# Kernel tuning notes

Hardware: AMD Instinct MI355X
Metric: run time of the kernel (lower is better)

## Reference

```python
import math
import jax
import jax.numpy as jnp
from jax import lax

D_MODEL = 2048
BATCH = 2
SEQ = 4096
DEPTH = 4

GRID_W = 64
CTX_LEN = 256
N_MIXERS = 4
NORM_EPS = 1e-6
D_FF = 4 * D_MODEL
N_ADA = 6
FNO_GROUPS = 4
GMLP_CHUNK = 128
GMLP_HEADS = 16
GMLP_WIDTH = D_MODEL
DIFF_HEADS = 8
DIFF_HEAD_DIM = D_MODEL // DIFF_HEADS // 2
DIFF_BLOCK_Q = 128
ROPE_THETA = 10000.0
GLA_HEADS = 4
GLA_DK = D_MODEL // 2
GLA_DV = D_MODEL
GLA_DK_HEAD = GLA_DK // GLA_HEADS
GLA_DV_HEAD = GLA_DV // GLA_HEADS
GLA_GATE_RANK = 16
GLA_TAU = 16.0
GLA_CHUNK = 64
GLA_IN = 2 * GLA_DK + 2 * GLA_DV + 2 * GLA_GATE_RANK


def _layer_count(kind):
    return len(range(kind, DEPTH, N_MIXERS))


def _rmsnorm(x, g, eps=NORM_EPS):
    xf = x.astype(jnp.float32)
    y = xf * lax.rsqrt(jnp.mean(xf * xf, axis=-1, keepdims=True) + eps)
    return (y * g.astype(jnp.float32)).astype(x.dtype)


def _layernorm(x, g, b, eps=1e-5):
    xf = x.astype(jnp.float32)
    mu = jnp.mean(xf, axis=-1, keepdims=True)
    xc = xf - mu
    var = jnp.mean(xc * xc, axis=-1, keepdims=True)
    return (xc * lax.rsqrt(var + eps) * g.astype(jnp.float32) + b.astype(jnp.float32)).astype(x.dtype)


def _modulate(x, g, shift, scale):
    return _rmsnorm(x, g) * (1 + scale) + shift


def _sq_relu_mlp(h, w_in, w_out):
    return jnp.square(jax.nn.relu(h @ w_in)) @ w_out


def fourier_mix(h, w_out):
    b, n, d = h.shape
    hg = h.astype(jnp.float32).reshape(b, n, FNO_GROUPS, d // FNO_GROUPS)
    f = jnp.fft.fftn(hg, axes=(1, 3), norm='ortho').real
    return f.reshape(b, n, d).astype(h.dtype) @ w_out


def chunk_gmlp(h, w_in, ln_g, ln_b, w_s, b_s, w_out):
    b, n, _ = h.shape
    z = jax.nn.gelu(h @ w_in, approximate=False)
    u, v = jnp.split(z, 2, axis=-1)
    v = _layernorm(v, ln_g, ln_b)
    vc = v.reshape(b, n // GMLP_CHUNK, GMLP_CHUNK, GMLP_HEADS, GMLP_WIDTH // GMLP_HEADS)
    s = jnp.einsum('hpq,bcqhe->bcphe', w_s, vc) + b_s.T[:, :, None]
    return (u * s.reshape(b, n, GMLP_WIDTH)) @ w_out


def _axial_rope(n, head_dim):
    rows = n // GRID_W
    row = jnp.broadcast_to(jnp.arange(rows)[:, None], (rows, GRID_W)).reshape(-1).astype(jnp.float32)
    col = jnp.broadcast_to(jnp.arange(GRID_W)[None, :], (rows, GRID_W)).reshape(-1).astype(jnp.float32)
    n_freq = head_dim // 4
    inv = ROPE_THETA ** (-jnp.arange(n_freq, dtype=jnp.float32) / n_freq)
    ang = jnp.concatenate([row[:, None] * inv, col[:, None] * inv], axis=-1)
    return jnp.cos(ang), jnp.sin(ang)


def _apply_rope(x, cos, sin):
    x1, x2 = jnp.split(x, 2, axis=-1)
    cos = cos.astype(x.dtype)
    sin = sin.astype(x.dtype)
    return jnp.concatenate([x1 * cos - x2 * sin, x1 * sin + x2 * cos], axis=-1)


def diff_attention(hx, hc, w_in, lam_vecs, subln_g, w_out, lam_init):
    b, n, d = hx.shape
    nh, hd = DIFF_HEADS, DIFF_HEAD_DIM

    def qkv(h):
        l = h.shape[1]
        q, k, v = jnp.split(h @ w_in, 3, axis=-1)
        q = q.reshape(b, l, nh, 2, hd).transpose(0, 2, 3, 1, 4)
        k = k.reshape(b, l, nh, 2, hd).transpose(0, 2, 3, 1, 4)
        v = v.reshape(b, l, nh, 2 * hd).transpose(0, 2, 1, 3)
        return q, k, v

    qx, kx, vx = qkv(hx)
    qc, kc, vc = qkv(hc)
    cos, sin = _axial_rope(n, hd)
    qx = _apply_rope(qx, cos, sin)
    kx = _apply_rope(kx, cos, sin)
    lam = (jnp.exp(jnp.sum(lam_vecs[0].astype(jnp.float32) * lam_vecs[1].astype(jnp.float32)))
           - jnp.exp(jnp.sum(lam_vecs[2].astype(jnp.float32) * lam_vecs[3].astype(jnp.float32)))
           + lam_init)
    scale = hd ** -0.5

    def attend(q, k, v):
        s = jnp.einsum('bhcqd,bhckd->bhcqk', q, k, preferred_element_type=jnp.float32) * scale
        p = jax.nn.softmax(s, axis=-1)
        a = p[:, :, 0] - lam * p[:, :, 1]
        return jnp.einsum('bhqk,bhkv->bhqv', a.astype(v.dtype), v)

    oc = attend(qc, kc, vc)
    k_all = jnp.concatenate([kx, kc], axis=3)
    v_all = jnp.concatenate([vx, vc], axis=2)
    nb = n // DIFF_BLOCK_Q
    q_blocks = jnp.moveaxis(qx.reshape(b, nh, 2, nb, DIFF_BLOCK_Q, hd), 3, 0)
    ox = lax.map(lambda qb: attend(qb, k_all, v_all), q_blocks)
    ox = jnp.moveaxis(ox, 0, 2).reshape(b, nh, n, 2 * hd)

    def finish(o):
        o = _rmsnorm(o, subln_g) * (1 - lam_init)
        return o.transpose(0, 2, 1, 3).reshape(b, o.shape[2], d) @ w_out

    return finish(ox), finish(oc)


def _gla_scan(q, k, v, g, s0):
    b, nh, l, _ = q.shape
    nc = l // GLA_CHUNK
    mask = jnp.tril(jnp.ones((GLA_CHUNK, GLA_CHUNK), dtype=bool))

    def to_chunks(t):
        return jnp.moveaxis(t.reshape(b, nh, nc, GLA_CHUNK, t.shape[-1]), 2, 0)

    def step(s, inp):
        qc, kc, vc, gc = inp
        bcum = jnp.cumsum(gc, axis=-2)
        blast = bcum[..., -1:, :]
        q_dec = qc * jnp.exp(bcum)
        k_inv = kc * jnp.exp(-bcum)
        k_tail = kc * jnp.exp(blast - bcum)
        att = jnp.where(mask, jnp.einsum('bhtd,bhsd->bhts', q_dec, k_inv), 0.0)
        o = jnp.einsum('bhtd,bhdv->bhtv', q_dec, s) + jnp.einsum('bhts,bhsv->bhtv', att, vc)
        s_new = jnp.exp(blast)[..., 0, :, None] * s + jnp.einsum('bhsd,bhsv->bhdv', k_tail, vc)
        return s_new, o

    s_final, o = lax.scan(step, s0, (to_chunks(q), to_chunks(k), to_chunks(v), to_chunks(g)))
    return jnp.moveaxis(o, 0, 2).reshape(b, nh, l, v.shape[-1]), s_final


def _gla_final_state(k, v, g):
    bcum = jnp.cumsum(g, axis=2)
    return jnp.einsum('bhsd,bhsv->bhdv', k * jnp.exp(bcum[:, :, -1:] - bcum), v)


def gla_mix(hx, hc, w_in, w_gate_up, b_gate, norm_g, w_out, need_ctx_out):
    b = hx.shape[0]
    splits = [GLA_DK, 2 * GLA_DK, 2 * GLA_DK + GLA_DV, 2 * GLA_DK + 2 * GLA_DV,
              2 * GLA_DK + 2 * GLA_DV + GLA_GATE_RANK]

    def project(h):
        l = h.shape[1]

        def heads(t, e):
            return t.reshape(b, l, GLA_HEADS, e).transpose(0, 2, 1, 3).astype(jnp.float32)

        q, k, v, r, gd_f, gd_b = jnp.split(h @ w_in, splits, axis=-1)

        def log_gate(gd, j):
            z = (gd @ w_gate_up[j] + b_gate[j]).astype(jnp.float32)
            return heads(jax.nn.log_sigmoid(z) / GLA_TAU, GLA_DK_HEAD)

        q = heads(q, GLA_DK_HEAD) * (GLA_DK_HEAD ** -0.5)
        return q, heads(k, GLA_DK_HEAD), heads(v, GLA_DV_HEAD), r, log_gate(gd_f, 0), log_gate(gd_b, 1)

    def flip(t):
        return jnp.flip(t, axis=2)

    def finish(o, r):
        o = _rmsnorm(o.astype(r.dtype), norm_g)
        l = o.shape[2]
        o = o.transpose(0, 2, 1, 3).reshape(b, l, GLA_DV)
        return (o * jax.nn.silu(r)) @ w_out

    qx, kx, vx, rx, gfx, gbx = project(hx)
    qc, kc, vc, rc, gfc, gbc = project(hc)
    zeros = jnp.zeros((b, GLA_HEADS, GLA_DK_HEAD, GLA_DV_HEAD), jnp.float32)
    if need_ctx_out:
        oc_f, sc_f = _gla_scan(qc, kc, vc, gfc, zeros)
        oc_b, sc_b = _gla_scan(flip(qc), flip(kc), flip(vc), flip(gbc), zeros)
        oc = finish(oc_f + flip(oc_b), rc)
    else:
        sc_f = _gla_final_state(kc, vc, gfc)
        sc_b = _gla_final_state(flip(kc), flip(vc), flip(gbc))
        oc = None
    ox_f, _ = _gla_scan(qx, kx, vx, gfx, sc_f)
    ox_b, _ = _gla_scan(flip(qx), flip(kx), flip(vx), flip(gbx), sc_b)
    return finish(ox_f + flip(ox_b), rx), oc


def setup_inputs(seed: int = 0) -> dict:
    key = jax.random.key(seed)
    keys = iter(jax.random.split(key, 32))
    f32 = jnp.float32
    d = D_MODEL

    def nrm(shape, scale):
        return jax.random.normal(next(keys), shape, f32) * scale

    def gain(shape):
        return 1.0 + 0.05 * jax.random.normal(next(keys), shape, f32)

    n_a, n_b, n_c, n_d = (_layer_count(m) for m in range(N_MIXERS))
    return {
        'x': nrm((BATCH, SEQ, d), 1.0),
        'c': nrm((BATCH, d), 1.0),
        'ctx': nrm((BATCH, CTX_LEN, d), 1.0),
        'c_ctx': nrm((d,), 1.0),
        'w_ada': nrm((DEPTH, d, N_ADA * d), 0.5 * d ** -0.5),
        'b_ada': nrm((DEPTH, N_ADA * d), 0.02),
        'g_norm_mix': gain((DEPTH, d)),
        'g_norm_ffn': gain((DEPTH, d)),
        'w_ffn_in': nrm((DEPTH, d, D_FF), d ** -0.5),
        'w_ffn_out': nrm((DEPTH, D_FF, d), D_FF ** -0.5),
        'g_final': gain((d,)),
        'fno_w_out': nrm((n_a, d, d), d ** -0.5),
        'gmlp_w_in': nrm((n_b, d, 2 * GMLP_WIDTH), d ** -0.5),
        'gmlp_ln_g': gain((n_b, GMLP_WIDTH)),
        'gmlp_ln_b': nrm((n_b, GMLP_WIDTH), 0.02),
        'gmlp_w_s': nrm((n_b, GMLP_HEADS, GMLP_CHUNK, GMLP_CHUNK), GMLP_CHUNK ** -0.5),
        'gmlp_b_s': gain((n_b, GMLP_HEADS, GMLP_CHUNK)),
        'gmlp_w_out': nrm((n_b, GMLP_WIDTH, d), GMLP_WIDTH ** -0.5),
        'diff_w_in': nrm((n_c, d, 3 * d), d ** -0.5),
        'diff_lambda': nrm((n_c, 4, DIFF_HEAD_DIM), 0.1),
        'diff_subln_g': gain((n_c, 2 * DIFF_HEAD_DIM)),
        'diff_w_out': nrm((n_c, d, d), d ** -0.5),
        'gla_w_in': nrm((n_d, d, GLA_IN), d ** -0.5),
        'gla_w_gate_up': nrm((n_d, 2, GLA_GATE_RANK, GLA_DK), GLA_GATE_RANK ** -0.5),
        'gla_b_gate': nrm((n_d, 2, GLA_DK), 0.1),
        'gla_norm_g': gain((n_d, GLA_DV_HEAD)),
        'gla_w_out': nrm((n_d, GLA_DV, d), GLA_DV ** -0.5),
    }


def reference(x, c, ctx, c_ctx, w_ada, b_ada, g_norm_mix, g_norm_ffn, w_ffn_in, w_ffn_out, g_final,
              fno_w_out, gmlp_w_in, gmlp_ln_g, gmlp_ln_b, gmlp_w_s, gmlp_b_s, gmlp_w_out,
              diff_w_in, diff_lambda, diff_subln_g, diff_w_out,
              gla_w_in, gla_w_gate_up, gla_b_gate, gla_norm_g, gla_w_out):
    silu_c = jax.nn.silu(c)
    silu_cc = jax.nn.silu(c_ctx)
    for i in range(DEPTH):
        kind, j = i % N_MIXERS, i // N_MIXERS
        last = i == DEPTH - 1
        mod_x = (silu_c @ w_ada[i] + b_ada[i])[:, None, :]
        mod_c = silu_cc @ w_ada[i] + b_ada[i]
        sh1, sc1, ga1, sh2, sc2, ga2 = jnp.split(mod_x, N_ADA, axis=-1)
        ch1, cs1, cg1, ch2, cs2, cg2 = jnp.split(mod_c, N_ADA, axis=-1)
        hx = _modulate(x, g_norm_mix[i], sh1, sc1)
        hc = _modulate(ctx, g_norm_mix[i], ch1, cs1)
        if kind == 0:
            ox, oc = fourier_mix(hx, fno_w_out[j]), fourier_mix(hc, fno_w_out[j])
        elif kind == 1:
            gp = (gmlp_w_in[j], gmlp_ln_g[j], gmlp_ln_b[j], gmlp_w_s[j], gmlp_b_s[j], gmlp_w_out[j])
            ox, oc = chunk_gmlp(hx, *gp), chunk_gmlp(hc, *gp)
        elif kind == 2:
            lam_init = 0.8 - 0.6 * math.exp(-0.3 * i)
            ox, oc = diff_attention(hx, hc, diff_w_in[j], diff_lambda[j], diff_subln_g[j],
                                    diff_w_out[j], lam_init)
        else:
            ox, oc = gla_mix(hx, hc, gla_w_in[j], gla_w_gate_up[j], gla_b_gate[j], gla_norm_g[j],
                             gla_w_out[j], not last)
        x = x + ga1 * ox
        x = x + ga2 * _sq_relu_mlp(_modulate(x, g_norm_ffn[i], sh2, sc2), w_ffn_in[i], w_ffn_out[i])
        if not last:
            ctx = ctx + cg1 * oc
            ctx = ctx + cg2 * _sq_relu_mlp(_modulate(ctx, g_norm_ffn[i], ch2, cs2), w_ffn_in[i], w_ffn_out[i])
    return _rmsnorm(x, g_final)
```

## Files before the change

### kernel.hip

```cpp
#include <hip/hip_runtime.h>
#include <math.h>
#include <stdio.h>
#include <stdint.h>
constexpr int D = 2048, BATCH = 2, SEQ = 4096, CTX = 256, RB = SEQ + CTX, M = BATCH * RB, DFF = 8192;
constexpr int NMOD = 6 * D;
#define LAS __attribute__((address_space(3)))
#define GAS __attribute__((address_space(1)))
typedef unsigned short bf16_t;
typedef short bf16x8 __attribute__((ext_vector_type(8)));
typedef float f32x4 __attribute__((ext_vector_type(4)));
typedef float f32x2 __attribute__((ext_vector_type(2)));
typedef float f32x16 __attribute__((ext_vector_type(16)));
typedef unsigned u32x4 __attribute__((ext_vector_type(4)));
typedef unsigned u32x2 __attribute__((ext_vector_type(2)));
typedef short s16x4 __attribute__((ext_vector_type(4)));

__device__ __forceinline__ unsigned cvt_pk_bf16(float lo, float hi) { unsigned r; asm volatile("v_cvt_pk_bf16_f32 %0, %1, %2" : "=v"(r) : "v"(lo), "v"(hi)); return r; }
__device__ __forceinline__ float bf2f(unsigned short h) { return __uint_as_float((unsigned)h << 16); }
__device__ __forceinline__ float bflo(unsigned w) { return __uint_as_float(w << 16); }
__device__ __forceinline__ float bfhi(unsigned w) { return __uint_as_float(w & 0xffff0000u); }
#define LDS_WAIT() asm volatile("s_waitcnt lgkmcnt(0)" ::: "memory")
#define VM_WAIT() asm volatile("s_waitcnt vmcnt(0)" ::: "memory")

__device__ __forceinline__ int mrow_of_tile(int pm) { const int b = pm >= 17 ? 1 : 0; const int t = pm - 17 * b; return t == 16 ? 2 : b; }

namespace pg8 {
constexpr int BM = 256, BK = 64, HALF = 128, HTB = HALF * BK * 2, STAGE_BYTES = 8 * HTB, NXCD = 8, WGM = 8;
__host__ __device__ __forceinline__ int lds_byte(int r, int c) { const int st = (r >> 4) * 2 + (c >> 5), rr = r & 15, cc = c & 31, ob = rr * 64 + cc * 2; return st * 1024 + (ob ^ (((ob >> 9) & 1) << 5)); }
__host__ __device__ __forceinline__ void stage_rc(int b, int& R, int& C) { const int st = b / 1024, sb = b % 1024, swz = sb ^ (((sb >> 9) & 1) << 5); R = (st >> 1) * 16 + swz / 64; C = (st & 1) * 32 + (swz % 64) / 2; }
__host__ __device__ __forceinline__ int perm32(int rho) { const int n = rho >> 4, i = rho & 15; return 8 * (i >> 2) + 4 * n + (i & 3); }

struct Unit { int pm, pn, z; size_t aoff, boff; };
struct Gemm { const bf16_t* A; const bf16_t* Bt; int lda, ldb, K; };

__device__ __forceinline__ bool static_tile(int i, int G, int c, int nM, int nN, int& pm, int& pn) {
    const int nwg = nM * nN; const long L = (long)i * G + c; if (L >= nwg) return false;
    int wgid = (int)L; { const int q = nwg / NXCD, r = nwg % NXCD, xcd = wgid % NXCD, off = wgid / NXCD; wgid = (xcd < r ? xcd * (q + 1) : r * (q + 1) + (xcd - r) * q) + off; }
    const int nig = WGM * nN, gid = wgid / nig, fm = gid * WGM, gsz = (nM - fm) < WGM ? (nM - fm) : WGM;
    pm = fm + ((wgid % nig) % gsz); pn = (wgid % nig) / gsz; return true;
}
struct Sched2D {
    int nM, nN, G, c, lda, ldb, skip_ctx;
    __device__ __forceinline__ bool next(int i, Unit& u) const {
        int pm, pn; if (!static_tile(i, G, c, nM, nN, pm, pn)) return false;
        if (skip_ctx) pm += (pm >= 16) ? 1 : 0;
        u.pm = pm; u.pn = pn; u.z = 0; u.aoff = (size_t)pm * BM * lda * 2; u.boff = (size_t)pn * BM * ldb * 2; return true;
    }
};

template <class Epi, class Sched, bool ALIGN_EPI>
__device__ __forceinline__ void gemm_phase(LAS unsigned char* lds, const Gemm g, const Sched& S, const Epi& E) {
    const int tid = threadIdx.x, wid = __builtin_amdgcn_readfirstlane(tid >> 6), lane = tid & 63, wr = wid >> 2, wc = wid & 3, fr = lane & 15, fq = lane >> 4;
    const int nt = g.K / BK;
    unsigned voffA[2], voffB[2];
#pragma unroll
    for (int i = 0; i < 2; ++i) { int R, C; stage_rc(tid * 16 + i * 8192, R, C); const int Rb = Epi::PERM ? ((R & ~31) + perm32(R & 31)) : R;
        voffA[i] = (unsigned)(R * g.lda + C) * 2u; voffB[i] = (unsigned)(Rb * g.ldb + C) * 2u; }
    const size_t kstep = (size_t)(BK * 2);
    const size_t hstepA = (size_t)HALF * g.lda * 2, hstepB = (size_t)HALF * g.ldb * 2;
    const unsigned ldsw = (unsigned)wid * 1024u;
    const int aoff = lds_byte(wr * 64 + fr, fq * 8), boff = lds_byte(wc * 32 + fr, fq * 8);
#define PG8_SA(b, h) (((b) * 2 + (h)) * HTB)
#define PG8_SB(b, h) ((4 + (b) * 2 + (h)) * HTB)
#define PG8_STAGE(bufoff, gbase, voff) do { _Pragma("unroll") for (int _i = 0; _i < 2; ++_i) \
        __builtin_amdgcn_global_load_lds((const unsigned*)((const char*)(gbase) + (voff)[_i]), (LAS unsigned*)(lds + (bufoff) + ldsw + _i * 8192), 16, 0, 0); } while (0)
#define PG8_LDA(dst, b, h) do { _Pragma("unroll") for (int m = 0; m < 4; ++m) _Pragma("unroll") for (int k = 0; k < 2; ++k) dst[m][k] = *(const LAS bf16x8*)(lds + PG8_SA(b, h) + aoff + m * 2048 + k * 1024); } while (0)
#define PG8_LDB(dst, b, h) do { _Pragma("unroll") for (int n = 0; n < 2; ++n) _Pragma("unroll") for (int k = 0; k < 2; ++k) dst[n][k] = *(const LAS bf16x8*)(lds + PG8_SB(b, h) + boff + n * 2048 + k * 1024); } while (0)
#define PG8_MMA(ai, bj, At, Bt) do { __builtin_amdgcn_s_setprio(1); _Pragma("unroll") for (int m = 0; m < 4; ++m) _Pragma("unroll") for (int n = 0; n < 2; ++n) _Pragma("unroll") for (int k = 0; k < 2; ++k) \
        acc[ai][bj][m][n] = __builtin_amdgcn_mfma_f32_16x16x32_bf16(Bt[n][k], At[m][k], acc[ai][bj][m][n], 0, 0, 0); __builtin_amdgcn_s_setprio(0); } while (0)
#define PG8_WAIT_V(n) asm volatile("s_waitcnt vmcnt(" #n ")" ::: "memory")
#define PG8_WAIT_L(n) asm volatile("s_waitcnt lgkmcnt(" #n ")" ::: "memory")
#define PG8_BAR __builtin_amdgcn_s_barrier()
#define PG8_SCHED __builtin_amdgcn_sched_barrier(0)
    Unit cur, nxt; int ui = 0;
    if (!S.next(0, cur)) return;
    f32x4 acc[2][2][4][2];
#pragma unroll
    for (int a = 0; a < 2; ++a)
#pragma unroll
        for (int b = 0; b < 2; ++b)
#pragma unroll
            for (int m = 0; m < 4; ++m)
#pragma unroll
                for (int n = 0; n < 2; ++n) acc[a][b][m][n] = (f32x4){0.f, 0.f, 0.f, 0.f};
    bf16x8 At[4][2], B0[2][2], B1[2][2];
    const char* cA = (const char*)g.A + cur.aoff; const char* cB = (const char*)g.Bt + cur.boff;
    PG8_STAGE(PG8_SB(0, 0), cB, voffB); PG8_STAGE(PG8_SB(0, 1), cB + hstepB, voffB); PG8_STAGE(PG8_SA(0, 0), cA, voffA); PG8_STAGE(PG8_SA(0, 1), cA + hstepA, voffA);
    if (wr == 1) PG8_BAR;
    PG8_WAIT_V(2); PG8_BAR;
    PG8_STAGE(PG8_SB(1, 0), cB + kstep, voffB); PG8_STAGE(PG8_SA(1, 0), cA + kstep, voffA); PG8_STAGE(PG8_SB(1, 1), cB + hstepB + kstep, voffB);
    PG8_WAIT_V(6); PG8_BAR;
    for (;;) {
        const bool has_next = S.next(ui + 1, nxt);
        const char* nA = has_next ? (const char*)g.A + nxt.aoff : cA; const char* nB = has_next ? (const char*)g.Bt + nxt.boff : cB;
        for (int t = 0; t < nt; t += 2) {
            const bool last = (t == nt - 2);
            const char* a1 = cA + (size_t)(t + 1) * kstep;
            const char* a2 = last ? nA : cA + (size_t)(t + 2) * kstep; const char* b2 = last ? nB : cB + (size_t)(t + 2) * kstep;
            const char* a3 = a2 + kstep; const char* b3 = b2 + kstep;
            PG8_LDB(B0, 0, 0); PG8_LDB(B1, 0, 1); PG8_SCHED; PG8_LDA(At, 0, 0); PG8_STAGE(PG8_SA(1, 1), a1 + hstepA, voffA);
            PG8_WAIT_V(8); PG8_WAIT_L(0); PG8_BAR; PG8_MMA(0, 0, At, B0); PG8_MMA(0, 1, At, B1); PG8_BAR; PG8_SCHED;
            PG8_LDA(At, 0, 1); PG8_STAGE(PG8_SB(0, 0), b2, voffB); PG8_STAGE(PG8_SB(0, 1), b2 + hstepB, voffB); PG8_STAGE(PG8_SA(0, 0), a2, voffA);
            PG8_WAIT_V(8); PG8_WAIT_L(0); PG8_BAR; PG8_MMA(1, 0, At, B0); PG8_MMA(1, 1, At, B1); PG8_BAR; PG8_SCHED;
            PG8_LDB(B0, 1, 0); PG8_LDB(B1, 1, 1); PG8_SCHED; PG8_LDA(At, 1, 0); PG8_STAGE(PG8_SA(0, 1), a2 + hstepA, voffA);
            PG8_WAIT_V(8); PG8_WAIT_L(0); PG8_BAR; PG8_MMA(0, 0, At, B0); PG8_MMA(0, 1, At, B1); PG8_BAR; PG8_SCHED;
            PG8_LDA(At, 1, 1); PG8_STAGE(PG8_SB(1, 0), b3, voffB); PG8_STAGE(PG8_SB(1, 1), b3 + hstepB, voffB); PG8_STAGE(PG8_SA(1, 0), a3, voffA);
            PG8_WAIT_V(8); PG8_WAIT_L(0); PG8_BAR; PG8_MMA(1, 0, At, B0); PG8_MMA(1, 1, At, B1); PG8_BAR; PG8_SCHED;
        }
        if constexpr (ALIGN_EPI) { if (wr == 0) PG8_BAR; }
        E(acc, cur, wr, wc, fr, fq);
        if (!has_next) break;
#pragma unroll
        for (int a = 0; a < 2; ++a)
#pragma unroll
            for (int b = 0; b < 2; ++b)
#pragma unroll
                for (int m = 0; m < 4; ++m)
#pragma unroll
                    for (int n = 0; n < 2; ++n) acc[a][b][m][n] = (f32x4){0.f, 0.f, 0.f, 0.f};
        cur = nxt; cA = nA; cB = nB; ++ui;
        if constexpr (ALIGN_EPI) { if (wr == 1) PG8_BAR; }
    }
    PG8_WAIT_V(0);
    if constexpr (!ALIGN_EPI) { if (wr == 0) PG8_BAR; }
    PG8_BAR;
#undef PG8_SA
#undef PG8_SB
#undef PG8_STAGE
#undef PG8_LDA
#undef PG8_LDB
#undef PG8_MMA
#undef PG8_WAIT_V
#undef PG8_WAIT_L
#undef PG8_BAR
#undef PG8_SCHED
}

__device__ __forceinline__ f32x2 gelu_pk(f32x2 v) {
    const f32x2 av = __builtin_elementwise_abs(v), d = av * 0.2316418882f + 1.0f;
    f32x2 t; t.x = __builtin_amdgcn_rcpf(d.x); t.y = __builtin_amdgcn_rcpf(d.y);
    f32x2 q = t * 0.5307027145f + (-0.7265760135f); q = q * t + 0.7107068705f; q = q * t + (-0.142248368f); q = q * t + 0.127414796f; q = q * t;
    const f32x2 s = (v * v) * (-0.72134752044f);
    f32x2 e; e.x = __builtin_amdgcn_exp2f(s.x); e.y = __builtin_amdgcn_exp2f(s.y);
    const f32x2 m = v * (q * e), r = v - m;
    f32x2 o; o.x = v.x < 0.f ? m.x : r.x; o.y = v.y < 0.f ? m.y : r.y; return o;
}
template <int ACT> struct EpiBf16 {
    static constexpr bool PERM = true;
    bf16_t* O; int ldc; float scale;
    __device__ __forceinline__ void operator()(const f32x4 (&acc)[2][2][4][2], const Unit& u, int wr, int wc, int fr, int fq) const {
        const int row0 = u.pm * BM + wr * 64 + fr, col0 = u.pn * BM + wc * 32 + 8 * fq;
#pragma unroll
        for (int ai = 0; ai < 2; ++ai)
#pragma unroll
            for (int m = 0; m < 4; ++m) { bf16_t* rowp = O + (size_t)(row0 + ai * HALF + m * 16) * ldc + col0;
#pragma unroll
                for (int bj = 0; bj < 2; ++bj) { f32x4 v0 = acc[ai][bj][m][0], v1 = acc[ai][bj][m][1];
                    if (ACT == 2) { v0 = __builtin_elementwise_max(v0, (f32x4){0.f, 0.f, 0.f, 0.f}); v1 = __builtin_elementwise_max(v1, (f32x4){0.f, 0.f, 0.f, 0.f}); v0 = v0 * v0; v1 = v1 * v1; }
                    else { v0 = v0 * scale; v1 = v1 * scale; }
                    u32x4 w; w.x = cvt_pk_bf16(v0[0], v0[1]); w.y = cvt_pk_bf16(v0[2], v0[3]); w.z = cvt_pk_bf16(v1[0], v1[1]); w.w = cvt_pk_bf16(v1[2], v1[3]);
                    *(u32x4*)(rowp + bj * HALF) = w; } }
    }
};
struct EpiResid {
    static constexpr bool PERM = false;
    float* X; const float* gate;
    __device__ __forceinline__ void operator()(const f32x4 (&acc)[2][2][4][2], const Unit& u, int wr, int wc, int fr, int fq) const {
        const int row0 = u.pm * BM + wr * 64 + fr, col0 = u.pn * BM + wc * 32 + 4 * fq;
        const float* gp = gate + (size_t)mrow_of_tile(u.pm) * NMOD + col0;
        f32x4 gv[2][2];
#pragma unroll
        for (int bj = 0; bj < 2; ++bj)
#pragma unroll
            for (int n = 0; n < 2; ++n) gv[bj][n] = *(const f32x4*)(gp + bj * HALF + n * 16);
#pragma unroll
        for (int ai = 0; ai < 2; ++ai)
#pragma unroll
            for (int m = 0; m < 4; ++m) { float* rowp = X + (size_t)(row0 + ai * HALF + m * 16) * D + col0;
#pragma unroll
                for (int bj = 0; bj < 2; ++bj)
#pragma unroll
                    for (int n = 0; n < 2; ++n) { f32x4* p = (f32x4*)(rowp + bj * HALF + n * 16); *p = *p + gv[bj][n] * acc[ai][bj][m][n]; } }
    }
};

template <bool STATS> struct EpiGeluStats {
    static constexpr bool PERM = true;
    bf16_t* O; int ldc; float* stats;
    __device__ __forceinline__ void operator()(const f32x4 (&acc)[2][2][4][2], const Unit& u, int wr, int wc, int fr, int fq) const {
        const int row0 = u.pm * BM + wr * 64 + fr, col0 = u.pn * BM + wc * 32 + 8 * fq;
        const bool st = STATS && (u.pn >= 8);
#pragma unroll
        for (int ai = 0; ai < 2; ++ai)
#pragma unroll
            for (int m = 0; m < 4; ++m) { const int row = row0 + ai * HALF + m * 16; bf16_t* rowp = O + (size_t)row * ldc + col0; float s = 0.f, q = 0.f;
#pragma unroll
                for (int bj = 0; bj < 2; ++bj) { f32x4 v0 = acc[ai][bj][m][0], v1 = acc[ai][bj][m][1];
                    f32x2 a = gelu_pk((f32x2){v0[0], v0[1]}), b = gelu_pk((f32x2){v0[2], v0[3]}), c = gelu_pk((f32x2){v1[0], v1[1]}), d = gelu_pk((f32x2){v1[2], v1[3]});
                    s += (a.x + a.y) + (b.x + b.y) + (c.x + c.y) + (d.x + d.y);
                    q += (a.x * a.x + a.y * a.y) + (b.x * b.x + b.y * b.y) + (c.x * c.x + c.y * c.y) + (d.x * d.x + d.y * d.y);
                    u32x4 w; w.x = cvt_pk_bf16(a.x, a.y); w.y = cvt_pk_bf16(b.x, b.y); w.z = cvt_pk_bf16(c.x, c.y); w.w = cvt_pk_bf16(d.x, d.y);
                    *(u32x4*)(rowp + bj * HALF) = w; }
                if (st) { s += __shfl_xor(s, 16); s += __shfl_xor(s, 32); q += __shfl_xor(q, 16); q += __shfl_xor(q, 32);
                    if (fq == 0) *(f32x2*)(stats + (((size_t)row * 8 + (u.pn - 8)) * 4 + wc) * 2) = (f32x2){s, q}; } }
    }
};
struct SchedChan {
    int G, c;
    __device__ __forceinline__ bool next(int i, Unit& u) const {
        const int L = i * G + c; if (L >= 544) return false;
        int b, g, pm, pn, ctx;
        if (L < 512) { ctx = 0; pn = L & 15; pm = (L >> 4) & 3; g = (L >> 6) & 3; b = L >> 8; }
        else { const int r = L - 512; ctx = 1; pn = 0; pm = r & 3; g = (r >> 2) & 3; b = r >> 4; }
        u.pm = pm; u.pn = pn; u.z = b | (g << 1) | (ctx << 3);
        u.aoff = (size_t)pm * BM * 512 * 2;
        u.boff = ((size_t)(b * RB + (ctx ? SEQ : pn * BM)) * D + g * 512) * 2;
        return true;
    }
};
struct EpiChan {
    static constexpr bool PERM = true;
    bf16_t* PB; bf16_t* PBc;
    __device__ __forceinline__ void operator()(const f32x4 (&acc)[2][2][4][2], const Unit& u, int wr, int wc, int fr, int fq) const {
        const int b = u.z & 1, g = (u.z >> 1) & 3, ctx = u.z >> 3;
        const int ldc = ctx ? 512 : 8192;
        bf16_t* base = (ctx ? PBc + (size_t)b * 2048 * 512 : PB + (size_t)b * 2048 * 8192) + (size_t)(g * 512 + (u.pm & 1) * 256) * ldc + (u.pm >> 1) * (ctx ? 256 : 4096) + u.pn * BM;
        const int row0 = wr * 64 + fr, col0 = wc * 32 + 8 * fq;
#pragma unroll
        for (int ai = 0; ai < 2; ++ai)
#pragma unroll
            for (int m = 0; m < 4; ++m) { bf16_t* rowp = base + (size_t)(row0 + ai * HALF + m * 16) * ldc + col0;
#pragma unroll
                for (int bj = 0; bj < 2; ++bj) { const f32x4 v0 = acc[ai][bj][m][0], v1 = acc[ai][bj][m][1];
                    u32x4 w; w.x = cvt_pk_bf16(v0[0], v0[1]); w.y = cvt_pk_bf16(v0[2], v0[3]); w.z = cvt_pk_bf16(v1[0], v1[1]); w.w = cvt_pk_bf16(v1[2], v1[3]);
                    *(u32x4*)(rowp + bj * HALF) = w; } }
    }
};
struct SchedPosL {
    int G, c;
    __device__ __forceinline__ bool next(int i, Unit& u) const {
        int pm, pn; if (!static_tile(i, G, c, 32, 8, pm, pn)) return false;
        const int b = pm >> 4; pm &= 15;
        u.pm = b * 17 + pm; u.pn = pn; u.z = b; u.aoff = (size_t)pm * BM * 8192 * 2; u.boff = ((size_t)b * 2048 + pn * BM) * 8192 * 2; return true;
    }
};
struct SchedPosC {
    int G, c;
    __device__ __forceinline__ bool next(int i, Unit& u) const {
        const int L = i * G + (G - 1 - c); if (L >= 16) return false;
        const int b = L >> 3, pn = L & 7;
        u.pm = b * 17 + 16; u.pn = pn; u.z = b; u.aoff = 0; u.boff = ((size_t)b * 2048 + pn * BM) * 512 * 2; return true;
    }
};

struct EpiQKV {
    static constexpr bool PERM = true;
    bf16_t* O; const float* rope;
    __device__ __forceinline__ void operator()(const f32x4 (&acc)[2][2][4][2], const Unit& u, int wr, int wc, int fr, int fq) const {
        const int rloc = wr * 64 + fr, col0 = u.pn * BM + wc * 32 + 8 * fq;
        const int mr = mrow_of_tile(u.pm); const bool dorope = (u.pn < 16) && (mr != 2);
        const int b = u.pm >= 17 ? 1 : 0, t0 = (u.pm - 17 * b) * BM; const int i0 = wc * 16 + 4 * fq;
#pragma unroll
        for (int ai = 0; ai < 2; ++ai)
#pragma unroll
            for (int m = 0; m < 4; ++m) { const int rl = rloc + ai * HALF + m * 16; bf16_t* rowp = O + (size_t)(u.pm * BM + rl) * 6144 + col0;
                f32x4 cs = {1.f, 1.f, 1.f, 1.f}, sn = {0.f, 0.f, 0.f, 0.f};
                if (dorope) { const int pos = t0 + rl; cs = *(const f32x4*)(rope + (size_t)pos * 64 + i0); sn = *(const f32x4*)(rope + (size_t)4096 * 64 + (size_t)pos * 64 + i0); }
#pragma unroll
                for (int bj = 0; bj < 2; ++bj) { const f32x4 v0 = acc[ai][bj][m][0], v1 = acc[ai][bj][m][1];
                    const float e0 = v0[0] * cs[0] - v0[1] * sn[0], o0 = v0[0] * sn[0] + v0[1] * cs[0];
                    const float e1 = v0[2] * cs[1] - v0[3] * sn[1], o1 = v0[2] * sn[1] + v0[3] * cs[1];
                    const float e2 = v1[0] * cs[2] - v1[1] * sn[2], o2 = v1[0] * sn[2] + v1[1] * cs[2];
                    const float e3 = v1[2] * cs[3] - v1[3] * sn[3], o3 = v1[2] * sn[3] + v1[3] * cs[3];
                    u32x4 w; w.x = cvt_pk_bf16(e0, o0); w.y = cvt_pk_bf16(e1, o1); w.z = cvt_pk_bf16(e2, o2); w.w = cvt_pk_bf16(e3, o3);
                    *(u32x4*)(rowp + bj * HALF) = w; } }
    }
};

struct EpiGla {
    static constexpr bool PERM = true;
    bf16_t* O; float* GD;
    __device__ __forceinline__ void operator()(const f32x4 (&acc)[2][2][4][2], const Unit& u, int wr, int wc, int fr, int fq) const {
        const int row0 = u.pm * BM + wr * 64 + fr, col0 = u.pn * BM + wc * 32 + 8 * fq;
        const bool gd = (u.pn == 24) && (wc == 0);
#pragma unroll
        for (int ai = 0; ai < 2; ++ai)
#pragma unroll
            for (int m = 0; m < 4; ++m) { const int row = row0 + ai * HALF + m * 16; bf16_t* rowp = O + (size_t)row * 6400 + col0;
#pragma unroll
                for (int bj = 0; bj < 2; ++bj) { const f32x4 v0 = acc[ai][bj][m][0], v1 = acc[ai][bj][m][1];
                    u32x4 w; w.x = cvt_pk_bf16(v0[0], v0[1]); w.y = cvt_pk_bf16(v0[2], v0[3]); w.z = cvt_pk_bf16(v1[0], v1[1]); w.w = cvt_pk_bf16(v1[2], v1[3]);
                    *(u32x4*)(rowp + bj * HALF) = w;
                    if (bj == 0 && gd) { *(f32x4*)(GD + (size_t)row * 32 + 8 * fq) = v0; *(f32x4*)(GD + (size_t)row * 32 + 8 * fq + 4) = v1; } } }
    }
};
}

#define XB_TMO      128
#define XB_XCNT(j)  (256  + 64 * (j))
#define XB_XSUB(j)  (1280 + 64 * (j))
#define XB_XGEN(j)  (2304 + 64 * (j))
#define XB_TOP      3328
#define XB_TOPGEN   3392
#define XCD_BAR_WORDS 3456
#define XB_SPIN_CAP (1u << 18)
__device__ __forceinline__ unsigned xb_ld(unsigned* p)              { return __hip_atomic_load(p, __ATOMIC_RELAXED, __HIP_MEMORY_SCOPE_AGENT); }
__device__ __forceinline__ unsigned xb_add(unsigned* p, unsigned v) { return __hip_atomic_fetch_add(p, v, __ATOMIC_RELAXED, __HIP_MEMORY_SCOPE_AGENT); }
__device__ __forceinline__ unsigned xb_xcc_id() { return (unsigned)__builtin_amdgcn_s_getreg((3 << 11) | 20) & 0xFu; }
#define XB_SPIN(cond, bar) do { unsigned _sp = 0; while (cond) { __builtin_amdgcn_s_sleep(1); \
    if ((++_sp & 255u) == 0u) { if (xb_ld(&(bar)[XB_TMO])) break; if (_sp > XB_SPIN_CAP) { atomicAdd(&(bar)[XB_TMO], 1u); break; } } } } while (0)
struct XcdBarrier { unsigned* bar; unsigned x; volatile LAS unsigned* st; };
__device__ __forceinline__ XcdBarrier xcd_barrier_post(unsigned* bar, volatile LAS unsigned* st) {
    XcdBarrier b; b.bar = bar; b.x = xb_xcc_id(); b.st = st;
    if (threadIdx.x == 0) (void)xb_add(&bar[XB_XCNT(b.x)], 1u);
    return b;
}
__device__ __forceinline__ void xcd_barrier_complete(unsigned* bar, unsigned x, unsigned& nloc, unsigned& nx) {
    const unsigned G = gridDim.x * gridDim.y * gridDim.z;
    unsigned sum, cnt, mine, sp = 0u;
    for (;;) {
        sum = 0u; cnt = 0u; mine = 0u;
#pragma unroll
        for (unsigned j = 0; j < 16; ++j) { const unsigned c = xb_ld(&bar[XB_XCNT(j)]); sum += c; cnt += (c > 0u) ? 1u : 0u; mine = (j == x) ? c : mine; }
        if (sum == G) break;
        __builtin_amdgcn_s_sleep(1);
        if ((++sp & 255u) == 0u) { if (xb_ld(&bar[XB_TMO])) break; if (sp > XB_SPIN_CAP) { atomicAdd(&bar[XB_TMO], 1u); break; } }
    }
    nloc = mine > 0u ? mine : 1u; nx = cnt > 0u ? cnt : 1u;
}
__device__ __forceinline__ void xcd_barrier(const XcdBarrier& b) {
    asm volatile("s_waitcnt vmcnt(0)" ::: "memory");
    __syncthreads();
    if (threadIdx.x == 0) {
        unsigned* bar = b.bar;
        __builtin_amdgcn_s_waitcnt(0);
        unsigned nloc = b.st[0], nx = b.st[1];
        if (nloc == 0u) { xcd_barrier_complete(bar, b.x, nloc, nx); b.st[0] = nloc; b.st[1] = nx; }
        const unsigned old = xb_add(&bar[XB_XSUB(b.x)], 1u);
        const unsigned gen = old / nloc;
        if (old + 1u == (gen + 1u) * nloc) {
            __builtin_amdgcn_fence(__ATOMIC_RELEASE, "agent");
            asm volatile("s_waitcnt vmcnt(0)" ::: "memory");
            const unsigned og = xb_add(&bar[XB_TOP], 1u);
            const unsigned tg = og / nx;
            if (og + 1u == (tg + 1u) * nx) xb_add(&bar[XB_TOPGEN], 1u);
            else XB_SPIN(xb_ld(&bar[XB_TOPGEN]) == tg, bar);
            __builtin_amdgcn_fence(__ATOMIC_ACQUIRE, "agent");
            xb_add(&bar[XB_XGEN(b.x)], 1u);
            asm volatile("s_waitcnt vmcnt(0)" ::: "memory");
        } else {
            XB_SPIN(xb_ld(&bar[XB_XGEN(b.x)]) == gen, bar);
            __builtin_amdgcn_fence(__ATOMIC_ACQUIRE, "agent");
            asm volatile("s_waitcnt vmcnt(0)" ::: "memory");
        }
    }
    __syncthreads();
}
constexpr size_t MiB = 1u << 20;
constexpr size_t WS_CTL = 0, CTL_ZERO_BYTES = 4 * MiB;
constexpr size_t WS_MOD = 1 * MiB;
constexpr size_t WS_WIN_T = 4 * MiB;
constexpr size_t WS_WOUT_T = WS_WIN_T + 128 * MiB;
constexpr size_t WS_FNO_T = WS_WOUT_T + 128 * MiB;
constexpr size_t WS_GMIN_T = WS_FNO_T + 8 * MiB;
constexpr size_t WS_GMOUT_T = WS_GMIN_T + 16 * MiB;
constexpr size_t WS_DFIN_T = WS_GMOUT_T + 8 * MiB;
constexpr size_t WS_DFOUT_T = WS_DFIN_T + 24 * MiB;
constexpr size_t WS_GLIN_T = WS_DFOUT_T + 8 * MiB;
constexpr size_t WS_GLOUT_T = WS_GLIN_T + 25 * MiB;
constexpr size_t WS_TC = WS_GLOUT_T + 8 * MiB;
constexpr size_t WS_PT = WS_TC + 1 * MiB;
constexpr size_t WS_PC = WS_PT + 64 * MiB;
constexpr size_t WS_ROPE = WS_PC + 1 * MiB;
constexpr size_t WS_GMWS = WS_ROPE + 2 * MiB;
constexpr size_t WS_XR = WS_GMWS + 1 * MiB;
constexpr size_t WS_H = WS_XR + 68 * MiB;
constexpr size_t WS_BIG = WS_H + 34 * MiB;
constexpr size_t WS_A2 = WS_BIG + 136 * MiB;
constexpr size_t WS_F1 = WS_A2 + 34 * MiB;
constexpr size_t WS_F2 = WS_F1 + 68 * MiB;
constexpr size_t WS_LNS = WS_F1;
constexpr size_t WS_G1 = WS_F2 + 68 * MiB;
constexpr size_t WS_NAIVE = WS_G1 + 128 * MiB;
constexpr size_t WS_END_MK = WS_NAIVE;

constexpr int NWAVES = 8;
constexpr int RING_BYTES = 131072, LDS_BYTES = 163840, MISC_OFF = LDS_BYTES - 1024;

struct Args { const float* in[27]; float* out; unsigned char* ws; int ph_lo, ph_hi, li, pad; };

struct Frame {
    LAS unsigned char* lds; volatile LAS unsigned* MISC; unsigned* ctl;
    int tid, lane, wave, vcu, G;
};
__device__ __forceinline__ float wave_sum(float v) {
#pragma unroll
    for (int o = 1; o < 64; o <<= 1) v += __shfl_xor(v, o);
    return v;
}
__device__ __forceinline__ unsigned f2bf(float f) { unsigned u = __float_as_uint(f); return (u + 0x7fffu + ((u >> 16) & 1u)) >> 16; }
__device__ __forceinline__ unsigned pk2(float lo, float hi) { return f2bf(lo) | (f2bf(hi) << 16); }

template <int MAP>
__device__ __forceinline__ void transpose_item(const float* W, int K, int N, bf16_t* WT, int ldt, LAS float* scr, int item, int lane) {
    const int nblk = N / 32, kb = item / nblk, nb = item % nblk, k0 = 64 * kb, n0 = 32 * nb;
#pragma unroll 8
    for (int i = 0; i < 32; ++i) { const int kk = 2 * i + (lane >> 5); scr[kk * 33 + (lane & 31)] = W[(size_t)(k0 + kk) * N + n0 + (lane & 31)]; }
    LDS_WAIT(); asm volatile("" ::: "memory");
    const int c = lane & 7;
#pragma unroll
    for (int j = 0; j < 4; ++j) { const int n = (lane >> 3) + 8 * j; const LAS float* s = scr + (8 * c) * 33 + n;
        u32x4 o; o.x = pk2(s[0 * 33], s[1 * 33]); o.y = pk2(s[2 * 33], s[3 * 33]); o.z = pk2(s[4 * 33], s[5 * 33]); o.w = pk2(s[6 * 33], s[7 * 33]);
        int nn = n0 + n;
        if (MAP == 1) { if (nn < 4096) { const int blk = nn >> 7, w = nn & 127, sgn = w >> 6, i2 = w & 63; nn = blk * 128 + 2 * i2 + sgn; } }
        *(u32x4*)(WT + (size_t)nn * ldt + k0 + 8 * c) = o; }
    LDS_WAIT(); asm volatile("" ::: "memory");
}
template <int MAP>
__device__ __forceinline__ void transpose_all(Frame& F, const float* W, int K, int N, bf16_t* WT) {
    LAS float* scr = (LAS float*)(F.lds + F.wave * 16384);
    const int gw = F.vcu * NWAVES + F.wave, NGW = F.G * NWAVES, nitems = (K / 64) * (N / 32);
    for (int it = gw; it < nitems; it += NGW) transpose_item<MAP>(W, K, N, WT, K, scr, it, F.lane);
}

__device__ __forceinline__ void phase_prologue(Frame& F, const Args& a) {
    unsigned char* ws = a.ws;
    const int gw = F.vcu * NWAVES + F.wave, NGW = F.G * NWAVES, lane = F.lane;
    {
        float* XR = (float*)(ws + WS_XR);
        for (int row = gw; row < M; row += NGW) {
            const int b = row >= RB ? 1 : 0, t = row - b * RB;
            const float* src = t < SEQ ? a.in[0] + (size_t)(b * SEQ + t) * D : a.in[2] + (size_t)(b * CTX + (t - SEQ)) * D;
            const f32x4* s4 = (const f32x4*)src + lane; f32x4* d4 = (f32x4*)(XR + (size_t)row * D) + lane;
#pragma unroll
            for (int j = 0; j < 8; ++j) d4[64 * j] = s4[64 * j];
        }
    }
    if (F.vcu < 192) {
        float* MOD = (float*)(ws + WS_MOD);
        const float* c = a.in[1]; const float* cc = a.in[3]; const float* wa = a.in[4]; const float* ba = a.in[5];
        const int l = F.vcu / 48, jg = F.vcu % 48, col = jg * 256 + 4 * lane, w = F.wave;
        const float* wp = wa + ((size_t)l * D + w * 256) * NMOD + col;
        f32x4 a0 = {0.f, 0.f, 0.f, 0.f}, a1 = a0, a2 = a0;
#pragma unroll 8
        for (int k = 0; k < 256; ++k) {
            const f32x4 wv = *(const f32x4*)(wp + (size_t)k * NMOD);
            const int kk = w * 256 + k;
            float c0 = c[kk], c1 = c[D + kk], c2 = cc[kk];
            c0 = c0 / (1.f + __expf(-c0)); c1 = c1 / (1.f + __expf(-c1)); c2 = c2 / (1.f + __expf(-c2));
            a0 = a0 + wv * c0; a1 = a1 + wv * c1; a2 = a2 + wv * c2;
        }
        LAS float* part = (LAS float*)F.lds;
        *(LAS f32x4*)(part + (w * 3 + 0) * 256 + 4 * lane) = a0; *(LAS f32x4*)(part + (w * 3 + 1) * 256 + 4 * lane) = a1; *(LAS f32x4*)(part + (w * 3 + 2) * 256 + 4 * lane) = a2;
        __syncthreads();
        for (int i = F.tid; i < 768; i += NWAVES * 64) { const int r = i >> 8, cj = i & 255; float sacc = ba[(size_t)l * NMOD + jg * 256 + cj];
#pragma unroll
            for (int ww = 0; ww < 8; ++ww) sacc += part[(ww * 3 + r) * 256 + cj];
            MOD[((size_t)l * 3 + r) * NMOD + jg * 256 + cj] = sacc; }
        __syncthreads();
    }
    for (int l = 0; l < 4; ++l) {
        transpose_all<0>(F, a.in[8] + (size_t)l * D * DFF, D, DFF, (bf16_t*)(ws + WS_WIN_T) + (size_t)l * DFF * D);
        transpose_all<0>(F, a.in[9] + (size_t)l * DFF * D, DFF, D, (bf16_t*)(ws + WS_WOUT_T) + (size_t)l * DFF * D);
    }
    transpose_all<0>(F, a.in[11], D, D, (bf16_t*)(ws + WS_FNO_T));
    transpose_all<0>(F, a.in[12], D, 4096, (bf16_t*)(ws + WS_GMIN_T));
    transpose_all<0>(F, a.in[17], D, D, (bf16_t*)(ws + WS_GMOUT_T));
    transpose_all<1>(F, a.in[18], D, 6144, (bf16_t*)(ws + WS_DFIN_T));
    transpose_all<0>(F, a.in[21], D, D, (bf16_t*)(ws + WS_DFOUT_T));
    transpose_all<0>(F, a.in[22], D, 6176, (bf16_t*)(ws + WS_GLIN_T));
    transpose_all<0>(F, a.in[26], D, D, (bf16_t*)(ws + WS_GLOUT_T));
    {
        u32x4* z = (u32x4*)((bf16_t*)(ws + WS_GLIN_T) + (size_t)6176 * D);
        const int n16 = 224 * D * 2 / 16;
        for (int i = gw * 64 + lane; i < n16; i += NGW * 64) z[i] = (u32x4){0u, 0u, 0u, 0u};
    }
    {
        bf16_t* TC = (bf16_t*)(ws + WS_TC); bf16_t* PT = (bf16_t*)(ws + WS_PT); bf16_t* PC = (bf16_t*)(ws + WS_PC);
        const int gt = gw * 64 + lane, NT = NGW * 64;
        for (int i = gt; i < 4096 * 8192 / 8; i += NT) {
            const int k = i >> 10, j0 = (i & 1023) * 8; const bool isn = j0 >= 4096; const int n0 = j0 & 4095; unsigned w[4];
#pragma unroll
            for (int e = 0; e < 8; e += 2) { float s0, c0, s1, c1; sincospif((float)((k * (n0 + e)) & 4095) * (1.f / 2048.f), &s0, &c0); sincospif((float)((k * (n0 + e + 1)) & 4095) * (1.f / 2048.f), &s1, &c1);
                w[e >> 1] = isn ? pk2(-s0, -s1) : pk2(c0, c1); }
            *(u32x4*)(PT + (size_t)k * 8192 + j0) = (u32x4){w[0], w[1], w[2], w[3]};
        }
        for (int i = gt; i < 1024 * 512 / 8; i += NT) {
            const int r = i >> 6, c0 = (i & 63) * 8; const bool isn = r >= 512; const int rr = r & 511; unsigned w[4];
#pragma unroll
            for (int e = 0; e < 8; e += 2) { float s0, cc0, s1, cc1; sincospif((float)((rr * (c0 + e)) & 511) * (1.f / 256.f), &s0, &cc0); sincospif((float)((rr * (c0 + e + 1)) & 511) * (1.f / 256.f), &s1, &cc1);
                w[e >> 1] = isn ? pk2(s0, s1) : pk2(cc0, cc1); }
            *(u32x4*)(TC + (size_t)r * 512 + c0) = (u32x4){w[0], w[1], w[2], w[3]};
        }
        for (int i = gt; i < 256 * 512 / 8; i += NT) {
            const int k = i >> 6, j0 = (i & 63) * 8; const bool isn = j0 >= 256; const int n0 = j0 & 255; unsigned w[4];
#pragma unroll
            for (int e = 0; e < 8; e += 2) { float s0, c0, s1, c1; sincospif((float)((k * (n0 + e)) & 255) * (1.f / 128.f), &s0, &c0); sincospif((float)((k * (n0 + e + 1)) & 255) * (1.f / 128.f), &s1, &c1);
                w[e >> 1] = isn ? pk2(-s0, -s1) : pk2(c0, c1); }
            *(u32x4*)(PC + (size_t)k * 512 + j0) = (u32x4){w[0], w[1], w[2], w[3]};
        }
        {
            float* rc = (float*)(ws + WS_ROPE); float* rs = rc + 4096 * 64;
            for (int i = gt; i < 4096 * 64; i += NT) { const int pos = i >> 6, j = i & 63; const float inv = powf(10000.f, -(float)(j & 31) * (1.f / 32.f));
                const float ang = (float)(j < 32 ? (pos >> 6) : (pos & 63)) * inv; float sn, cs; sincosf(ang, &sn, &cs); rc[i] = cs; rs[i] = sn; }
        }
        const float* wsf = a.in[15]; bf16_t* wsb = (bf16_t*)(ws + WS_GMWS);
        for (int i = gt; i < 16 * 128 * 128 / 8; i += NT) { const f32x4 x0 = *(const f32x4*)(wsf + (size_t)i * 8), x1 = *(const f32x4*)(wsf + (size_t)i * 8 + 4);
            *(u32x4*)(wsb + (size_t)i * 8) = (u32x4){pk2(x0.x, x0.y), pk2(x0.z, x0.w), pk2(x1.x, x1.y), pk2(x1.z, x1.w)}; }
    }
}

__device__ __forceinline__ void phase_modulate(Frame& F, const float* X, const float* g, const float* shift, const float* scale, bf16_t* H, bool skip_ctx) {
    const int gw = F.vcu * NWAVES + F.wave, NGW = F.G * NWAVES, lane = F.lane;
    for (int row = gw; row < M; row += NGW) {
        const int mr = mrow_of_tile(row >> 8);
        if (skip_ctx && mr == 2) continue;
        const f32x4* xr = (const f32x4*)(X + (size_t)row * D) + lane;
        f32x4 v[8]; float s = 0.f;
#pragma unroll
        for (int j = 0; j < 8; ++j) { v[j] = xr[64 * j]; s += (v[j].x * v[j].x + v[j].y * v[j].y) + (v[j].z * v[j].z + v[j].w * v[j].w); }
        const float r = rsqrtf(wave_sum(s) * (1.f / D) + 1e-6f);
        const f32x4* g4 = (const f32x4*)g + lane; const f32x4* sc4 = (const f32x4*)(scale + (size_t)mr * NMOD) + lane; const f32x4* sh4 = (const f32x4*)(shift + (size_t)mr * NMOD) + lane;
        u32x2* o8 = (u32x2*)(H + (size_t)row * D) + lane;
#pragma unroll
        for (int j = 0; j < 8; ++j) { const f32x4 o = v[j] * r * g4[64 * j] * (sc4[64 * j] + 1.f) + sh4[64 * j];
            u32x2 w; w.x = cvt_pk_bf16(o.x, o.y); w.y = cvt_pk_bf16(o.z, o.w); o8[64 * j] = w; }
    }
}
__device__ __forceinline__ void phase_final(Frame& F, const float* X, const float* g, float* out) {
    const int gw = F.vcu * NWAVES + F.wave, NGW = F.G * NWAVES, lane = F.lane;
    for (int orow = gw; orow < BATCH * SEQ; orow += NGW) {
        const int b = orow >> 12, t = orow & 4095;
        const f32x4* xr = (const f32x4*)(X + (size_t)(b * RB + t) * D) + lane;
        f32x4 v[8]; float s = 0.f;
#pragma unroll
        for (int j = 0; j < 8; ++j) { v[j] = xr[64 * j]; s += (v[j].x * v[j].x + v[j].y * v[j].y) + (v[j].z * v[j].z + v[j].w * v[j].w); }
        const float r = rsqrtf(wave_sum(s) * (1.f / D) + 1e-6f);
        const f32x4* g4 = (const f32x4*)g + lane; f32x4* o4 = (f32x4*)(out + (size_t)orow * D) + lane;
#pragma unroll
        for (int j = 0; j < 8; ++j) o4[64 * j] = v[j] * r * g4[64 * j];
    }
}

__device__ __forceinline__ void phase_spatial(Frame& F, const bf16_t* Z, const float* LNS, const float* ln_g, const float* ln_b, const bf16_t* WsB, const float* b_s, bf16_t* OUT) {
    LAS bf16_t* VT = (LAS bf16_t*)(F.lds); LAS float* S = (LAS float*)(F.lds + 36864); LAS float* ST = (LAS float*)(F.lds + 104448);
    const int tid = F.tid, lane = F.lane, w = F.wave, l32 = lane & 31, hi = lane >> 5;
    for (int unit = F.vcu; unit < 68 * 16; unit += F.G) {
        const int chunk = unit >> 4, h = unit & 15; const int row0 = chunk * 128;
        if (tid < 128) { float sm = 0.f, sq = 0.f; const f32x2* pp = (const f32x2*)(LNS + (size_t)(row0 + tid) * 64);
#pragma unroll
            for (int j = 0; j < 32; ++j) { const f32x2 t = pp[j]; sm += t.x; sq += t.y; }
            const float mu = sm * (1.f / 2048.f); const float var = sq * (1.f / 2048.f) - mu * mu;
            ST[tid * 2] = mu; ST[tid * 2 + 1] = rsqrtf(fmaxf(var, 0.f) + 1e-5f); }
        __syncthreads();
#pragma unroll
        for (int i = 0; i < 4; ++i) { const int idx = tid + 512 * i, q = idx >> 4, e8 = (idx & 15) * 8;
            const u32x4 raw = *(const u32x4*)(Z + (size_t)(row0 + q) * 4096 + 2048 + h * 128 + e8);
            const float mu = ST[q * 2], rs = ST[q * 2 + 1];
            const f32x4 g0 = *(const f32x4*)(ln_g + h * 128 + e8), g1 = *(const f32x4*)(ln_g + h * 128 + e8 + 4), b0 = *(const f32x4*)(ln_b + h * 128 + e8), b1 = *(const f32x4*)(ln_b + h * 128 + e8 + 4);
            float v[8] = {bflo(raw.x), bfhi(raw.x), bflo(raw.y), bfhi(raw.y), bflo(raw.z), bfhi(raw.z), bflo(raw.w), bfhi(raw.w)};
            const float gg[8] = {g0.x, g0.y, g0.z, g0.w, g1.x, g1.y, g1.z, g1.w}, bb[8] = {b0.x, b0.y, b0.z, b0.w, b1.x, b1.y, b1.z, b1.w};
#pragma unroll
            for (int j = 0; j < 8; ++j) { const float o = (v[j] - mu) * rs * gg[j] + bb[j]; VT[(e8 + j) * 136 + q] = (bf16_t)f2bf(o); } }
        __syncthreads();
        const int pt = w >> 1, et0 = (w & 1) * 2;
        f32x16 acc0 = {}, acc1 = {};
        const bf16_t* Ap = WsB + ((size_t)h * 128 + pt * 32 + l32) * 128 + hi * 8;
#pragma unroll
        for (int ks = 0; ks < 8; ++ks) {
            const bf16x8 af = *(const bf16x8*)(Ap + ks * 16);
            const bf16x8 b0 = *(const LAS bf16x8*)(VT + (et0 * 32 + l32) * 136 + ks * 16 + hi * 8);
            const bf16x8 b1 = *(const LAS bf16x8*)(VT + ((et0 + 1) * 32 + l32) * 136 + ks * 16 + hi * 8);
            acc0 = __builtin_amdgcn_mfma_f32_32x32x16_bf16(af, b0, acc0, 0, 0, 0);
            acc1 = __builtin_amdgcn_mfma_f32_32x32x16_bf16(af, b1, acc1, 0, 0, 0);
        }
#pragma unroll
        for (int r = 0; r < 16; ++r) { const int p = pt * 32 + (r & 3) + 8 * (r >> 2) + 4 * hi; const float bs = b_s[h * 128 + p];
            S[p * 132 + et0 * 32 + l32] = acc0[r] + bs; S[p * 132 + (et0 + 1) * 32 + l32] = acc1[r] + bs; }
        __syncthreads();
#pragma unroll
        for (int i = 0; i < 4; ++i) { const int idx = tid + 512 * i, p = idx >> 4, e8 = (idx & 15) * 8;
            const u32x4 raw = *(const u32x4*)(Z + (size_t)(row0 + p) * 4096 + h * 128 + e8);
            const LAS float* sp = S + p * 132 + e8;
            u32x4 o; o.x = cvt_pk_bf16(bflo(raw.x) * sp[0], bfhi(raw.x) * sp[1]); o.y = cvt_pk_bf16(bflo(raw.y) * sp[2], bfhi(raw.y) * sp[3]);
            o.z = cvt_pk_bf16(bflo(raw.z) * sp[4], bfhi(raw.z) * sp[5]); o.w = cvt_pk_bf16(bflo(raw.w) * sp[6], bfhi(raw.w) * sp[7]);
            *(u32x4*)(OUT + (size_t)(row0 + p) * D + h * 128 + e8) = o; }
        __syncthreads();
    }
}

__device__ __forceinline__ void phase_lnstats(Frame& F, const bf16_t* Z, float* LNS) {
    const int gw = F.vcu * NWAVES + F.wave, NGW = F.G * NWAVES, lane = F.lane;
    for (int row = gw; row < M; row += NGW) {
        const u32x4* zr = (const u32x4*)(Z + (size_t)row * 4096 + 2048) + lane; float s = 0.f, q = 0.f;
#pragma unroll
        for (int j = 0; j < 4; ++j) { const u32x4 r = zr[64 * j]; const float v[8] = {bflo(r.x), bfhi(r.x), bflo(r.y), bfhi(r.y), bflo(r.z), bfhi(r.z), bflo(r.w), bfhi(r.w)};
#pragma unroll
            for (int e = 0; e < 8; ++e) { s += v[e]; q += v[e] * v[e]; } }
        s = wave_sum(s); q = wave_sum(q);
        if (lane < 32) *(f32x2*)(LNS + (size_t)row * 64 + lane * 2) = lane == 0 ? (f32x2){s, q} : (f32x2){0.f, 0.f};
    }
}
namespace attn {
using bf16 = unsigned short;
using f32x8  = __attribute__((ext_vector_type(8))) float;
constexpr int D_ = 128, NW = 8, QBLK = 32, KVBLK = 64;
constexpr float SCALE = 0.088388347648318440f;
constexpr float THR = 8.f;
constexpr size_t SHM_V = KVBLK * D_ * 2, SHM_K = KVBLK * D_ * 2, SHM_ATTN = 2 * SHM_V + 2 * SHM_K + NW * 64 * 4;
#define KSWZ(row, colB) ((row) * 256 + ((colB) ^ (((row) & 7) << 4)))
#define SBAR() __builtin_amdgcn_sched_barrier(0)
__device__ __forceinline__ int crow(int r, int hi) { return (r & 3) + 8 * (r >> 2) + 4 * hi; }
__device__ __forceinline__ unsigned cvtpk(float lo, float hi) { unsigned r; asm volatile("v_cvt_pk_bf16_f32 %0, %1, %2" : "=v"(r) : "v"(lo), "v"(hi)); return r; }
__device__ __forceinline__ bf16x8 ld8(const bf16* p) { return *reinterpret_cast<const bf16x8*>(p); }

__device__ __forceinline__ void partialSM(f32x16& p0, f32x16& p1, float& m_reg, float& mn, float& alpha) {
  constexpr float C = SCALE * 1.4426950408889634f;
  float pmax = p0[0]; for (int r = 1; r < 16; ++r) pmax = fmaxf(pmax, p0[r]); for (int r = 0; r < 16; ++r) pmax = fmaxf(pmax, p1[r]);
  { auto rr = __builtin_amdgcn_permlane32_swap(__float_as_uint(pmax), __float_as_uint(pmax), false, false);
    pmax = fmaxf(__uint_as_float(rr[0]), __uint_as_float(rr[1])); }
  if (__builtin_expect(__all(pmax - m_reg <= THR / SCALE), 1)) { mn = m_reg; alpha = 1.f; }
  else { mn = fmaxf(m_reg, pmax); alpha = __builtin_amdgcn_exp2f((m_reg - mn) * C); m_reg = mn; }
  float mnC = -mn * C;
  for (int r = 0; r < 16; ++r) p0[r] = fmaf(p0[r], C, mnC); for (int r = 0; r < 16; ++r) p1[r] = fmaf(p1[r], C, mnC);
  for (int r = 0; r < 16; ++r) p0[r] = __builtin_amdgcn_exp2f(p0[r]);
}
__device__ __forceinline__ void finishSM(f32x16& p0, f32x16& p1, float alpha, float& l_reg, bf16x8& pa0, bf16x8& pa1, bf16x8& pa2, bf16x8& pa3) {
  for (int r = 0; r < 16; ++r) p1[r] = __builtin_amdgcn_exp2f(p1[r]);
  float ps = 0; for (int r = 0; r < 16; ++r) ps += p0[r]; for (int r = 0; r < 16; ++r) ps += p1[r];
  { auto rr = __builtin_amdgcn_permlane32_swap(__float_as_uint(ps), __float_as_uint(ps), false, false);
    ps = __uint_as_float(rr[0]) + __uint_as_float(rr[1]); }
  l_reg = l_reg * alpha + ps;
#define PK4(P, BASE, OUT) do { unsigned a0 = cvtpk(P[BASE + 0], P[BASE + 1]), a1 = cvtpk(P[BASE + 2], P[BASE + 3]);   \
    unsigned b0 = cvtpk(P[BASE + 4], P[BASE + 5]), b1 = cvtpk(P[BASE + 6], P[BASE + 7]);                              \
    auto r0 = __builtin_amdgcn_permlane32_swap(a0, b0, false, false); auto r1 = __builtin_amdgcn_permlane32_swap(a1, b1, false, false); \
    u32x4 w = {r0[0], r1[0], r0[1], r1[1]}; OUT = *reinterpret_cast<bf16x8*>(&w); } while (0)
  PK4(p0, 0, pa0); PK4(p0, 8, pa1); PK4(p1, 0, pa2); PK4(p1, 8, pa3);
#undef PK4
}
__device__ __forceinline__ void qkt(f32x16& p0, f32x16& p1, const bf16* Ks, const bf16x8* qr, int r32, int hi) {
  p0 = f32x16{}; p1 = f32x16{};
  for (int d0 = 0; d0 < 8; ++d0) { int cb = (d0 * 16 + hi * 8) * 2;
    bf16x8 b0 = *reinterpret_cast<const bf16x8*>((const char*)Ks + KSWZ(r32, cb));
    bf16x8 b1 = *reinterpret_cast<const bf16x8*>((const char*)Ks + KSWZ(32 + r32, cb));
    p0 = __builtin_amdgcn_mfma_f32_32x32x16_bf16(b0, qr[d0], p0, 0, 0, 0);
    p1 = __builtin_amdgcn_mfma_f32_32x32x16_bf16(b1, qr[d0], p1, 0, 0, 0); }
}
__device__ __forceinline__ int v_st(int k, int c) { const int kk = (k & ~0xC) | ((k & 4) << 1) | ((k & 8) >> 1); return ((kk >> 3) * 4 + (c >> 5)) * 512 + ((kk & 7) * 32 + (c & 31)) * 2; }
__device__ __forceinline__ int v_rd_base(int lane) { return ((lane & 3) << 3) | (((lane >> 2) & 3) << 6) | (((lane >> 4) & 1) << 5) | (((lane >> 5) & 1) << 8); }
constexpr int v_rd_off(int d0, int ks, int half) { return d0 * 512 + ks * 4096 + half * 2048; }
template <int OFF> __device__ __forceinline__ s16x4 tr_read(int vb) {
  s16x4 r; asm volatile("ds_read_b64_tr_b16 %0, %1 offset:%2" : "=&v"(r) : "v"(vb), "i"(OFF) : "memory"); return r;
}
template <int D0> __device__ __forceinline__ void pv_one(f32x16& od, int vb, bf16x8 pa0, bf16x8 pa1, bf16x8 pa2, bf16x8 pa3) {
  const s16x4 l0 = tr_read<v_rd_off(D0, 0, 0)>(vb), h0 = tr_read<v_rd_off(D0, 0, 1)>(vb), l1 = tr_read<v_rd_off(D0, 1, 0)>(vb), h1 = tr_read<v_rd_off(D0, 1, 1)>(vb);
  const s16x4 l2 = tr_read<v_rd_off(D0, 2, 0)>(vb), h2 = tr_read<v_rd_off(D0, 2, 1)>(vb), l3 = tr_read<v_rd_off(D0, 3, 0)>(vb), h3 = tr_read<v_rd_off(D0, 3, 1)>(vb);
  asm volatile("s_waitcnt lgkmcnt(0)" ::: "memory"); SBAR();
#define PK(L, H) (bf16x8){L[0], L[1], L[2], L[3], H[0], H[1], H[2], H[3]}
  od = __builtin_amdgcn_mfma_f32_32x32x16_bf16(pa0, PK(l0, h0), od, 0, 0, 0);
  od = __builtin_amdgcn_mfma_f32_32x32x16_bf16(pa1, PK(l1, h1), od, 0, 0, 0);
  od = __builtin_amdgcn_mfma_f32_32x32x16_bf16(pa2, PK(l2, h2), od, 0, 0, 0);
  od = __builtin_amdgcn_mfma_f32_32x32x16_bf16(pa3, PK(l3, h3), od, 0, 0, 0);
#undef PK
}
__device__ __forceinline__ void pv_d0(f32x16* o, int vb, bf16x8 pa0, bf16x8 pa1, bf16x8 pa2, bf16x8 pa3) {
  pv_one<0>(o[0], vb, pa0, pa1, pa2, pa3); pv_one<1>(o[1], vb, pa0, pa1, pa2, pa3); pv_one<2>(o[2], vb, pa0, pa1, pa2, pa3); pv_one<3>(o[3], vb, pa0, pa1, pa2, pa3);
}
template <int LDQ, int LDK, int LDO>
__device__ __forceinline__ void attn_dense_body(const bf16* __restrict__ Qb, const bf16* __restrict__ Kh, const bf16* __restrict__ Vh, float* __restrict__ Ob, int seq, char* lds) {
  const int tid = threadIdx.x, wid = tid >> 6, lane = tid & 63, r32 = lane & 31, hi = lane >> 5;
  bf16* V_lds = (bf16*)lds; bf16* K_lds = (bf16*)(lds + 2 * SHM_V);
  float* ws = (float*)(lds + 2 * SHM_V + 2 * SHM_K) + wid * 64; float* li_l = ws; float* al_l = ws + 32;
  float m_reg = -1e30f, l_reg = 0; f32x16 o[4] = {}; bf16x8 qr[8];
  const bf16* Qw = Qb + (long)(wid * QBLK + r32) * LDQ + hi * 8;
#pragma unroll
  for (int d0 = 0; d0 < 8; ++d0) qr[d0] = ld8(Qw + d0 * 16);
  const int sr = tid >> 4, sc = (tid & 15) * 8, vst0 = v_st(sr, sc), vst1 = v_st(32 + sr, sc);
  const int vb0 = (int)(uintptr_t)V_lds + v_rd_base(lane);
  struct { bf16x8 vs0, vs1, ks0, ks1; } sr_[2];
#define SLOAD(i, k0) do { sr_[i].vs0 = ld8(&Vh[(long)((k0) + sr) * LDK + sc]); sr_[i].vs1 = ld8(&Vh[(long)((k0) + 32 + sr) * LDK + sc]); \
    sr_[i].ks0 = ld8(&Kh[(long)((k0) + sr) * LDK + sc]); sr_[i].ks1 = ld8(&Kh[(long)((k0) + 32 + sr) * LDK + sc]); } while (0)
#define SWRITE(b, i) do { *(bf16x8*)((char*)V_lds + (b) * SHM_V + vst0) = sr_[i].vs0;          \
    *(bf16x8*)((char*)V_lds + (b) * SHM_V + vst1) = sr_[i].vs1; int kc = sc * 2;               \
    *(bf16x8*)((char*)K_lds + (b) * SHM_K + KSWZ(sr, kc)) = sr_[i].ks0;                       \
    *(bf16x8*)((char*)K_lds + (b) * SHM_K + KSWZ(32 + sr, kc)) = sr_[i].ks1; } while (0)
#define SWAIT() asm volatile("s_waitcnt vmcnt(4)" ::: "memory")
#define RESC(a) do { if (__any((a) < 1.f)) { if (hi == 0) al_l[r32] = (a); asm volatile("s_waitcnt lgkmcnt(0)" ::: "memory"); \
    for (int d = 0; d < 4; ++d) for (int r = 0; r < 16; ++r) o[d][r] *= al_l[crow(r, hi)]; } } while (0)
  f32x16 pA0, pA1, pB0, pB1; float mnA, mnB, alA, alB; bf16x8 pa0, pa1, pa2, pa3; const int NT = seq / KVBLK;
  constexpr int SE = 0, SO = 1;
  SLOAD(SE, 0); asm volatile("s_waitcnt vmcnt(0)" ::: "memory"); SWRITE(0, SE); __syncthreads();
  qkt(pA0, pA1, K_lds, qr, r32, hi); partialSM(pA0, pA1, m_reg, mnA, alA);
  SLOAD(SO, KVBLK); if (2 < NT) SLOAD(SE, 2 * KVBLK);
  SWAIT(); SWRITE(1, SO); __syncthreads();
  for (int j = 1; j + 1 < NT; j += 2) {
    SBAR(); qkt(pB0, pB1, (bf16*)((char*)K_lds + SHM_K), qr, r32, hi);
    finishSM(pA0, pA1, alA, l_reg, pa0, pa1, pa2, pa3); SBAR();
    SLOAD(SO, (j + 2) * KVBLK); SBAR();
    pv_d0(o, vb0, pa0, pa1, pa2, pa3); partialSM(pB0, pB1, m_reg, mnB, alB);
    __syncthreads(); SWAIT(); SWRITE(0, SE);
    RESC(alB); __syncthreads();
    SBAR(); qkt(pA0, pA1, K_lds, qr, r32, hi);
    finishSM(pB0, pB1, alB, l_reg, pa0, pa1, pa2, pa3); SBAR();
    if (j + 3 < NT) SLOAD(SE, (j + 3) * KVBLK); SBAR();
    pv_d0(o, vb0 + (int)SHM_V, pa0, pa1, pa2, pa3); partialSM(pA0, pA1, m_reg, mnA, alA);
    __syncthreads(); SWAIT(); SWRITE(1, SO);
    RESC(alA); __syncthreads();
  }
  SBAR(); qkt(pB0, pB1, (bf16*)((char*)K_lds + SHM_K), qr, r32, hi);
  finishSM(pA0, pA1, alA, l_reg, pa0, pa1, pa2, pa3); SBAR();
  pv_d0(o, vb0, pa0, pa1, pa2, pa3); partialSM(pB0, pB1, m_reg, mnB, alB);
  __syncthreads(); RESC(alB);
  finishSM(pB0, pB1, alB, l_reg, pa0, pa1, pa2, pa3); SBAR();
  pv_d0(o, vb0 + (int)SHM_V, pa0, pa1, pa2, pa3);
  if (hi == 0) li_l[r32] = l_reg; asm volatile("s_waitcnt lgkmcnt(0)" ::: "memory");
  float rli[16];
#pragma unroll
  for (int r = 0; r < 16; ++r) rli[r] = __builtin_amdgcn_rcpf(li_l[crow(r, hi)]);
  float* Ow = Ob + (long)(wid * QBLK) * LDO;
#pragma unroll
  for (int r = 0; r < 16; ++r) { int orow = crow(r, hi);
    for (int d0 = 0; d0 < 4; ++d0) Ow[(long)orow * LDO + d0 * 32 + r32] = o[d0][r] * rli[r]; }
  __syncthreads();
#undef SLOAD
#undef SWRITE
#undef SWAIT
#undef RESC
}
#undef KSWZ
#undef SBAR
}

__device__ __forceinline__ void phase_attention(Frame& F, const bf16_t* QKV, float* O0, float* O1, char* lds) {
    for (int L = (int)blockIdx.x; L < 1088; L += F.G) {
        int b, h, comp, vh, qb, seq; long krow0, qrow0;
        if (L < 1024) { qb = L & 15; vh = (L >> 4) & 1; comp = (L >> 5) & 1; h = (L >> 6) & 7; b = L >> 9; seq = RB; krow0 = (long)b * RB; qrow0 = krow0 + qb * 256; }
        else { const int r = L - 1024; vh = r & 1; comp = (r >> 1) & 1; h = (r >> 2) & 7; b = r >> 5; seq = CTX; krow0 = (long)b * RB + SEQ; qrow0 = krow0; }
        const bf16_t* Q = QKV + qrow0 * 6144 + h * 256 + comp * 128;
        const bf16_t* K = QKV + krow0 * 6144 + 2048 + h * 256 + comp * 128;
        const bf16_t* V = QKV + krow0 * 6144 + 4096 + h * 256 + vh * 128;
        float* O = (comp ? O1 : O0) + qrow0 * 2048 + h * 256 + vh * 128;
        attn::attn_dense_body<6144, 6144, 2048>(Q, K, V, O, seq, lds);
    }
}
__device__ __forceinline__ void phase_diffcombine(Frame& F, const float* O0, const float* O1, const float* lamv, const float* g, bf16_t* OUT) {
    const int gw = F.vcu * NWAVES + F.wave, NGW = F.G * NWAVES, lane = F.lane;
    constexpr float LAM_INIT = 0.47071301834358414f;
    const float d0 = wave_sum(lamv[lane] * lamv[128 + lane] + lamv[64 + lane] * lamv[192 + lane]);
    const float d1 = wave_sum(lamv[256 + lane] * lamv[384 + lane] + lamv[320 + lane] * lamv[448 + lane]);
    const float lam = expf(d0) - expf(d1) + LAM_INIT;
    const f32x4 g4 = *(const f32x4*)(g + 4 * lane) * (1.f - LAM_INIT);
    for (int row = gw; row < M; row += NGW) {
#pragma unroll
        for (int h = 0; h < 8; ++h) {
            const f32x4 a = *(const f32x4*)(O0 + (size_t)row * D + h * 256 + 4 * lane), bq = *(const f32x4*)(O1 + (size_t)row * D + h * 256 + 4 * lane);
            const f32x4 o = a - bq * lam;
            const float ss = wave_sum((o.x * o.x + o.y * o.y) + (o.z * o.z + o.w * o.w));
            const float r = rsqrtf(ss * (1.f / 256.f) + 1e-6f);
            const f32x4 y = o * r * g4;
            u32x2 w; w.x = cvt_pk_bf16(y.x, y.y); w.y = cvt_pk_bf16(y.z, y.w);
            *(u32x2*)(OUT + (size_t)row * D + h * 256 + 4 * lane) = w;
        }
    }
}
constexpr size_t G_QD = WS_G1, G_KT = WS_G1 + 34 * MiB, G_VT = WS_G1 + 68 * MiB, G_ATT = WS_G1 + 102 * MiB, G_DEC = WS_G1 + 111 * MiB, G_GD = WS_G1 + 113 * MiB;
__device__ __forceinline__ void phase_gla_pre(Frame& F, const bf16_t* P, const float* GD, const float* wup, const float* bgate, unsigned char* ws) {
    LAS bf16_t* QDs = (LAS bf16_t*)(F.lds); LAS bf16_t* KIs = (LAS bf16_t*)(F.lds + 33792); LAS float* gds = (LAS float*)(F.lds + 67584); LAS float* tot = (LAS float*)(F.lds + 71680);
    bf16_t* QD = (bf16_t*)(ws + G_QD); bf16_t* KT = (bf16_t*)(ws + G_KT); bf16_t* VT = (bf16_t*)(ws + G_VT); bf16_t* ATT = (bf16_t*)(ws + G_ATT); float* DEC = (float*)(ws + G_DEC);
    const int tid = F.tid, lane = F.lane, w = F.wave, d = tid & 255, th = tid >> 8;
    for (int unit = F.vcu; unit < 1088; unit += F.G) {
        const int dir = unit & 1, h = (unit >> 1) & 3, uidx = unit >> 3; const int b = uidx >= 68 ? 1 : 0, c = uidx - 68 * b; const bool isctx = c >= 64;
        const size_t row0 = (size_t)b * RB + (size_t)c * 64;
        { const int t = tid >> 3, r2 = (tid & 7) * 2; const f32x2 gv = *(const f32x2*)(GD + (row0 + t) * 32 + dir * 16 + r2); gds[t * 16 + r2] = gv.x; gds[t * 16 + r2 + 1] = gv.y; }
        float wu[16];
#pragma unroll
        for (int r = 0; r < 16; ++r) wu[r] = wup[(size_t)(dir * 16 + r) * 1024 + h * 256 + d];
        const float bgv = bgate[dir * 1024 + h * 256 + d];
        if (dir == 0) {
            u32x4 pk[8];
#pragma unroll
            for (int s8 = 0; s8 < 8; ++s8) { unsigned short e[8];
#pragma unroll
                for (int j = 0; j < 8; ++j) e[j] = P[(row0 + s8 * 8 + j) * 6400 + 2048 + h * 512 + tid];
                pk[s8] = (u32x4){(unsigned)e[0] | ((unsigned)e[1] << 16), (unsigned)e[2] | ((unsigned)e[3] << 16), (unsigned)e[4] | ((unsigned)e[5] << 16), (unsigned)e[6] | ((unsigned)e[7] << 16)}; }
            u32x4* dst = (u32x4*)(VT + ((size_t)uidx * 2048 + h * 512 + tid) * 64);
#pragma unroll
            for (int s8 = 0; s8 < 8; ++s8) dst[s8] = pk[s8];
        }
        __syncthreads();
        float bc[32]; float run = 0.f;
#pragma unroll
        for (int i = 0; i < 32; ++i) { const int t = th * 32 + i; float z = bgv;
#pragma unroll
            for (int r = 0; r < 16; ++r) z = fmaf(gds[t * 16 + r], wu[r], z);
            bc[i] = (fminf(z, 0.f) - log1pf(__expf(-fabsf(z)))) * 0.0625f; }
        if (dir == 0) {
#pragma unroll
            for (int i = 0; i < 32; ++i) { run += bc[i]; bc[i] = run; }
        } else {
#pragma unroll
            for (int i = 31; i >= 0; --i) { run += bc[i]; bc[i] = run; }
        }
        tot[th * 256 + d] = run;
        __syncthreads();
        const float t0v = tot[d], t1v = tot[256 + d]; const float blast = t0v + t1v;
        const float addv = (dir == 0) ? (th == 1 ? t0v : 0.f) : (th == 0 ? t1v : 0.f);
        unsigned ktp[16];
#pragma unroll
        for (int i = 0; i < 32; i += 2) {
            float kt2[2];
#pragma unroll
            for (int e = 0; e < 2; ++e) { const int t = th * 32 + i + e; const float bcum = bc[i + e] + addv;
                const float qv = bf2f(P[(row0 + t) * 6400 + h * 256 + d]), kv = bf2f(P[(row0 + t) * 6400 + 1024 + h * 256 + d]);
                const float ex = __expf(bcum); const float qd = qv * 0.0625f * ex, ki = kv * __expf(-bcum); kt2[e] = kv * __expf(blast - bcum);
                const bf16_t qb = (bf16_t)f2bf(qd);
                QDs[t * 264 + d] = qb; KIs[t * 264 + d] = (bf16_t)f2bf(ki);
                if (!isctx) QD[((size_t)dir * M + row0 + t) * 1024 + h * 256 + d] = qb; }
            ktp[i >> 1] = cvt_pk_bf16(kt2[0], kt2[1]);
        }
        { u32x4* dst = (u32x4*)(KT + ((((size_t)dir * 136 + uidx) * 4 + h) * 256 + d) * 64 + th * 32);
#pragma unroll
          for (int j = 0; j < 4; ++j) dst[j] = (u32x4){ktp[4 * j], ktp[4 * j + 1], ktp[4 * j + 2], ktp[4 * j + 3]}; }
        if (th == 0) DEC[(((size_t)dir * 136 + uidx) * 4 + h) * 256 + d] = __expf(blast);
        __syncthreads();
        if (!isctx) {
            const int fr = lane & 15, fq = lane >> 4;
#pragma unroll
            for (int tl = 0; tl < 2; ++tl) { const int tile = 2 * w + tl, ti = tile >> 2, si = tile & 3; f32x4 acc = {0.f, 0.f, 0.f, 0.f};
#pragma unroll
                for (int ks = 0; ks < 8; ++ks) { const bf16x8 af = *(const LAS bf16x8*)(QDs + (ti * 16 + fr) * 264 + ks * 32 + fq * 8), bfr = *(const LAS bf16x8*)(KIs + (si * 16 + fr) * 264 + ks * 32 + fq * 8);
                    acc = __builtin_amdgcn_mfma_f32_16x16x32_bf16(af, bfr, acc, 0, 0, 0); }
                bf16_t* ap = ATT + ((((size_t)dir * 136 + uidx) * 4 + h) * 64) * 64;
#pragma unroll
                for (int i = 0; i < 4; ++i) { const int t = ti * 16 + 4 * fq + i, s = si * 16 + fr; const bool keep = dir == 0 ? (s <= t) : (s >= t);
                    ap[t * 64 + s] = (bf16_t)f2bf(keep ? acc[i] : 0.f); } }
        }
        __syncthreads();
    }
}
__device__ __forceinline__ void phase_gla_scan(Frame& F, unsigned char* ws, float* O0, float* O1) {
    LAS bf16_t* QDs = (LAS bf16_t*)(F.lds); LAS bf16_t* KTs = (LAS bf16_t*)(F.lds + 33792); LAS bf16_t* VTs = (LAS bf16_t*)(F.lds + 70656); LAS bf16_t* ATs = (LAS bf16_t*)(F.lds + 75264);
    LAS float* DECs = (LAS float*)(F.lds + 84480); LAS float* PART = (LAS float*)(F.lds + 85504);
    const bf16_t* QD = (const bf16_t*)(ws + G_QD); const bf16_t* KT = (const bf16_t*)(ws + G_KT); const bf16_t* VT = (const bf16_t*)(ws + G_VT); const bf16_t* ATT = (const bf16_t*)(ws + G_ATT); const float* DEC = (const float*)(ws + G_DEC);
    const int tid = F.tid, lane = F.lane, w = F.wave, l32 = lane & 31, hi = lane >> 5;
    for (int L = (int)blockIdx.x; L < 256; L += F.G) {
        const int slice = L & 15, combo = L >> 4, dir = combo & 1, h = (combo >> 1) & 3, b = combo >> 3;
        float* Od = dir ? O1 : O0;
        f32x16 S = {};
        u32x4 rq[4], rk[4], rv, ra, rd;
        rv = (u32x4){0u, 0u, 0u, 0u}; rd = rv;
#define GLA_LOAD(j) do { const int cc = dir == 0 ? ((j) < 4 ? 64 + (j) : (j) - 4) : 67 - (j); const int uidx = b * 68 + cc; const size_t row0 = (size_t)b * RB + (size_t)cc * 64; \
            const size_t kb = (((size_t)dir * 136 + uidx) * 4 + h); \
            _Pragma("unroll") for (int i = 0; i < 4; ++i) { const int idx = tid + 512 * i; rq[i] = *(const u32x4*)(QD + ((size_t)dir * M + row0 + (idx >> 5)) * 1024 + h * 256 + (idx & 31) * 8); \
                rk[i] = *(const u32x4*)(KT + kb * 16384 + (size_t)idx * 8); } \
            if (tid < 256) rv = *(const u32x4*)(VT + ((size_t)uidx * 2048 + h * 512 + slice * 32 + (tid >> 3)) * 64 + (tid & 7) * 8); \
            ra = *(const u32x4*)(ATT + kb * 4096 + (size_t)tid * 8); \
            if (tid < 64) rd = *(const u32x4*)(DEC + kb * 256 + tid * 4); } while (0)
        GLA_LOAD(0);
        for (int j = 0; j < 68; ++j) {
            const int cc = dir == 0 ? (j < 4 ? 64 + j : j - 4) : 67 - j; const bool isctx = cc >= 64; const size_t row0 = (size_t)b * RB + (size_t)cc * 64;
#pragma unroll
            for (int i = 0; i < 4; ++i) { const int idx = tid + 512 * i; *(LAS u32x4*)(QDs + (idx >> 5) * 264 + (idx & 31) * 8) = rq[i]; *(LAS u32x4*)(KTs + (idx >> 3) * 72 + (idx & 7) * 8) = rk[i]; }
            if (tid < 256) *(LAS u32x4*)(VTs + (tid >> 3) * 72 + (tid & 7) * 8) = rv;
            *(LAS u32x4*)(ATs + (tid >> 3) * 72 + (tid & 7) * 8) = ra;
            if (tid < 64) *(LAS u32x4*)(DECs + tid * 4) = rd;
            __syncthreads();
            if (j + 1 < 68) GLA_LOAD(j + 1);
            bf16x8 vb[4];
#pragma unroll
            for (int ks = 0; ks < 4; ++ks) vb[ks] = *(const LAS bf16x8*)(VTs + l32 * 72 + ks * 16 + hi * 8);
            if (!isctx) {
                bf16x8 sb[2];
#pragma unroll
                for (int jj = 0; jj < 2; ++jj) { u32x4 t4 = {cvt_pk_bf16(S[8 * jj + 0], S[8 * jj + 1]), cvt_pk_bf16(S[8 * jj + 2], S[8 * jj + 3]), cvt_pk_bf16(S[8 * jj + 4], S[8 * jj + 5]), cvt_pk_bf16(S[8 * jj + 6], S[8 * jj + 7])};
                    sb[jj] = *reinterpret_cast<bf16x8*>(&t4); }
                f32x16 ao[2] = {};
#pragma unroll
                for (int tt = 0; tt < 2; ++tt)
#pragma unroll
                    for (int jj = 0; jj < 2; ++jj) { const LAS bf16_t* qp = QDs + (tt * 32 + l32) * 264 + 32 * w + 16 * jj + 4 * hi;
                        const u32x2 lo = *(const LAS u32x2*)qp, hi2 = *(const LAS u32x2*)(qp + 8); u32x4 a4 = {lo.x, lo.y, hi2.x, hi2.y};
                        ao[tt] = __builtin_amdgcn_mfma_f32_32x32x16_bf16(*reinterpret_cast<bf16x8*>(&a4), sb[jj], ao[tt], 0, 0, 0); }
                if (w < 2) {
#pragma unroll
                    for (int ks = 0; ks < 4; ++ks) { const bf16x8 af = *(const LAS bf16x8*)(ATs + (w * 32 + l32) * 72 + ks * 16 + hi * 8);
                        if (w == 0) ao[0] = __builtin_amdgcn_mfma_f32_32x32x16_bf16(af, vb[ks], ao[0], 0, 0, 0); else ao[1] = __builtin_amdgcn_mfma_f32_32x32x16_bf16(af, vb[ks], ao[1], 0, 0, 0); }
                }
#pragma unroll
                for (int tt = 0; tt < 2; ++tt)
#pragma unroll
                    for (int r = 0; r < 16; ++r) PART[(w * 64 + tt * 32 + (r & 3) + 8 * (r >> 2) + 4 * hi) * 32 + l32] = ao[tt][r];
            }
#pragma unroll
            for (int r = 0; r < 16; ++r) S[r] *= DECs[32 * w + (r & 3) + 8 * (r >> 2) + 4 * hi];
#pragma unroll
            for (int ks = 0; ks < 4; ++ks) { const bf16x8 af = *(const LAS bf16x8*)(KTs + (32 * w + l32) * 72 + ks * 16 + hi * 8);
                S = __builtin_amdgcn_mfma_f32_32x32x16_bf16(af, vb[ks], S, 0, 0, 0); }
            __syncthreads();
            if (!isctx) { const int t = tid >> 3, v4 = (tid & 7) * 4; f32x4 acc = *(const LAS f32x4*)(PART + t * 32 + v4);
#pragma unroll
                for (int ww = 1; ww < 8; ++ww) acc = acc + *(const LAS f32x4*)(PART + (ww * 64 + t) * 32 + v4);
                *(f32x4*)(Od + (row0 + t) * D + h * 512 + slice * 32 + v4) = acc; }
        }
#undef GLA_LOAD
        __syncthreads();
    }
}
__device__ __forceinline__ void phase_gla_finish(Frame& F, const float* O0, const float* O1, const bf16_t* P, const float* g, bf16_t* OUT) {
    const int gw = F.vcu * NWAVES + F.wave, NGW = F.G * NWAVES, lane = F.lane;
    const f32x4 ga = *(const f32x4*)(g + 8 * lane), gb = *(const f32x4*)(g + 8 * lane + 4);
    for (int lr = gw; lr < BATCH * SEQ; lr += NGW) {
        const size_t row = (size_t)(lr >> 12) * RB + (lr & 4095);
#pragma unroll
        for (int h = 0; h < 4; ++h) {
            const size_t o = row * D + h * 512 + 8 * lane;
            const f32x4 a0 = *(const f32x4*)(O0 + o) + *(const f32x4*)(O1 + o), a1 = *(const f32x4*)(O0 + o + 4) + *(const f32x4*)(O1 + o + 4);
            const float ss = wave_sum((a0.x * a0.x + a0.y * a0.y) + (a0.z * a0.z + a0.w * a0.w) + (a1.x * a1.x + a1.y * a1.y) + (a1.z * a1.z + a1.w * a1.w));
            const float rn = rsqrtf(ss * (1.f / 512.f) + 1e-6f);
            const u32x4 rr = *(const u32x4*)(P + row * 6400 + 4096 + h * 512 + 8 * lane);
            const float rv[8] = {bflo(rr.x), bfhi(rr.x), bflo(rr.y), bfhi(rr.y), bflo(rr.z), bfhi(rr.z), bflo(rr.w), bfhi(rr.w)};
            float y[8] = {a0.x * ga.x, a0.y * ga.y, a0.z * ga.z, a0.w * ga.w, a1.x * gb.x, a1.y * gb.y, a1.z * gb.z, a1.w * gb.w};
#pragma unroll
            for (int e = 0; e < 8; ++e) y[e] = y[e] * rn * (rv[e] / (1.f + __expf(-rv[e])));
            *(u32x4*)(OUT + o) = (u32x4){cvt_pk_bf16(y[0], y[1]), cvt_pk_bf16(y[2], y[3]), cvt_pk_bf16(y[4], y[5]), cvt_pk_bf16(y[6], y[7])};
        }
    }
}
enum { PH_PRO = 0, L0_MOD = 1, L0_CH = 2, L0_POS = 3, L0_OUT = 4, L0_FMOD = 5, L0_FIN = 6, L0_FOUT = 7,
       L1_MOD = 8, L1_IN = 9, L1_SP = 10, L1_OUT = 11, L1_FMOD = 12, L1_FIN = 13, L1_FOUT = 14,
       L2_MOD = 15, L2_QKV = 16, L2_ATT = 17, L2_CMB = 18, L2_OUT = 19, L2_FMOD = 20, L2_FIN = 21, L2_FOUT = 22,
       L3_MOD = 23, L3_IN = 24, L3_G1 = 25, L3_G2 = 26, L3_FSH = 27, L3_OUT = 28, L3_FMOD = 29, L3_FIN = 30, L3_FOUT = 31, PH_FINAL = 32, NPH = 33 };

__global__ void __launch_bounds__(NWAVES * 64, 2) mk_fwd(Args args) {
    extern __shared__ __attribute__((aligned(16))) unsigned char lds_raw[];
    Frame F;
    F.lds = (LAS unsigned char*)lds_raw; F.MISC = (volatile LAS unsigned*)(F.lds + MISC_OFF);
    F.tid = threadIdx.x; F.lane = F.tid & 63; F.wave = __builtin_amdgcn_readfirstlane(F.tid >> 6);
    F.G = gridDim.x; { const int bx = blockIdx.x; F.vcu = (F.G % 8 == 0) ? (bx % 8) * (F.G / 8) + bx / 8 : bx; }
    unsigned char* ws = args.ws; F.ctl = (unsigned*)(ws + WS_CTL);
    for (int u = F.tid; u < (LDS_BYTES - MISC_OFF) / 4; u += NWAVES * 64) ((LAS unsigned*)(F.lds + MISC_OFF))[u] = 0u;
    __syncthreads();
    const int lo = args.ph_lo, hi = args.ph_hi;
    XcdBarrier bar; bar.bar = F.ctl + args.li * XCD_BAR_WORDS; bar.x = 0; bar.st = F.MISC + 8;
    if (hi - lo > 1) bar = xcd_barrier_post(F.ctl + args.li * XCD_BAR_WORDS, F.MISC + 8);
#define IN(k) (lo <= (k) && (k) < hi)
#define SEAM(k) do { if (IN(k) && IN((k) + 1)) xcd_barrier(bar); } while (0)
    float* XR = (float*)(ws + WS_XR); const float* MOD = (const float*)(ws + WS_MOD);
    bf16_t* H = (bf16_t*)(ws + WS_H); bf16_t* BIG = (bf16_t*)(ws + WS_BIG);
    const int cu = (int)blockIdx.x;

    if (IN(PH_PRO)) { phase_prologue(F, args); SEAM(PH_PRO); }

#define FFN_PHASES(l, P_FMOD, P_FIN, P_FOUT, SKIPC) \
    if (IN(P_FMOD)) { const float* mod = MOD + (size_t)(l) * 3 * NMOD; phase_modulate(F, XR, args.in[7] + (l) * D, mod + 3 * D, mod + 4 * D, H, SKIPC); SEAM(P_FMOD); } \
    if (IN(P_FIN)) { pg8::Gemm g{H, (const bf16_t*)(ws + WS_WIN_T) + (size_t)(l) * DFF * D, D, D, D}; pg8::Sched2D S{(SKIPC) ? 32 : 34, DFF / 256, F.G, cu, D, D, SKIPC}; \
        pg8::EpiBf16<2> E{BIG, DFF, 1.f}; pg8::gemm_phase<pg8::EpiBf16<2>, pg8::Sched2D, true>(F.lds, g, S, E); SEAM(P_FIN); } \
    if (IN(P_FOUT)) { const float* mod = MOD + (size_t)(l) * 3 * NMOD; pg8::Gemm g{BIG, (const bf16_t*)(ws + WS_WOUT_T) + (size_t)(l) * DFF * D, DFF, DFF, DFF}; \
        pg8::Sched2D S{(SKIPC) ? 32 : 34, D / 256, F.G, cu, DFF, DFF, SKIPC}; pg8::EpiResid E{XR, mod + 5 * D}; \
        pg8::gemm_phase<pg8::EpiResid, pg8::Sched2D, true>(F.lds, g, S, E); SEAM(P_FOUT); }


    bf16_t* A2 = (bf16_t*)(ws + WS_A2);
    if (IN(L0_MOD)) { phase_modulate(F, XR, args.in[6] + 0 * D, MOD + 0 * D, MOD + 1 * D, H, false); SEAM(L0_MOD); }
    if (IN(L0_CH)) { pg8::Gemm g{(const bf16_t*)(ws + WS_TC), H, 512, D, 512}; pg8::SchedChan S{F.G, cu}; pg8::EpiChan E{BIG, BIG + (size_t)2 * 2048 * 8192};
        pg8::gemm_phase<pg8::EpiChan, pg8::SchedChan, true>(F.lds, g, S, E); SEAM(L0_CH); }
    if (IN(L0_POS)) {
        { pg8::Gemm g{(const bf16_t*)(ws + WS_PT), BIG, 8192, 8192, 8192}; pg8::SchedPosL S{F.G, cu}; pg8::EpiBf16<0> E{A2, D, 0.00069053396600248786f};
          pg8::gemm_phase<pg8::EpiBf16<0>, pg8::SchedPosL, true>(F.lds, g, S, E); }
        { pg8::Gemm g{(const bf16_t*)(ws + WS_PC), BIG + (size_t)2 * 2048 * 8192, 512, 512, 512}; pg8::SchedPosC S{F.G, cu}; pg8::EpiBf16<0> E{A2, D, 0.0027621358640099515f};
          pg8::gemm_phase<pg8::EpiBf16<0>, pg8::SchedPosC, true>(F.lds, g, S, E); }
        SEAM(L0_POS); }
    if (IN(L0_OUT)) { pg8::Gemm g{A2, (const bf16_t*)(ws + WS_FNO_T), D, D, D}; pg8::Sched2D S{34, D / 256, F.G, cu, D, D, 0}; pg8::EpiResid E{XR, MOD + 2 * D};
        pg8::gemm_phase<pg8::EpiResid, pg8::Sched2D, true>(F.lds, g, S, E); SEAM(L0_OUT); }
    FFN_PHASES(0, L0_FMOD, L0_FIN, L0_FOUT, 0)

    if (IN(L1_MOD)) { const float* mod = MOD + (size_t)1 * 3 * NMOD; phase_modulate(F, XR, args.in[6] + 1 * D, mod + 0 * D, mod + 1 * D, H, false); SEAM(L1_MOD); }
    if (IN(L1_IN)) { pg8::Gemm g{H, (const bf16_t*)(ws + WS_GMIN_T), D, D, D}; pg8::Sched2D S{34, 16, F.G, cu, D, D, 0}; pg8::EpiGeluStats<true> E{BIG, 4096, (float*)(ws + WS_LNS)};
        pg8::gemm_phase<pg8::EpiGeluStats<true>, pg8::Sched2D, true>(F.lds, g, S, E); SEAM(L1_IN); }
    if (IN(L1_SP)) { phase_spatial(F, BIG, (const float*)(ws + WS_LNS), args.in[13], args.in[14], (const bf16_t*)(ws + WS_GMWS), args.in[16], A2); SEAM(L1_SP); }
    if (IN(L1_OUT)) { const float* mod = MOD + (size_t)1 * 3 * NMOD; pg8::Gemm g{A2, (const bf16_t*)(ws + WS_GMOUT_T), D, D, D}; pg8::Sched2D S{34, D / 256, F.G, cu, D, D, 0}; pg8::EpiResid E{XR, mod + 2 * D};
        pg8::gemm_phase<pg8::EpiResid, pg8::Sched2D, true>(F.lds, g, S, E); SEAM(L1_OUT); }
    FFN_PHASES(1, L1_FMOD, L1_FIN, L1_FOUT, 0)

    float* F1 = (float*)(ws + WS_F1); float* F2 = (float*)(ws + WS_F2);
    if (IN(L2_MOD)) { const float* mod = MOD + (size_t)2 * 3 * NMOD; phase_modulate(F, XR, args.in[6] + 2 * D, mod + 0 * D, mod + 1 * D, H, false); SEAM(L2_MOD); }
    if (IN(L2_QKV)) { pg8::Gemm g{H, (const bf16_t*)(ws + WS_DFIN_T), D, D, D}; pg8::Sched2D S{34, 24, F.G, cu, D, D, 0}; pg8::EpiQKV E{BIG, (const float*)(ws + WS_ROPE)};
        pg8::gemm_phase<pg8::EpiQKV, pg8::Sched2D, true>(F.lds, g, S, E); SEAM(L2_QKV); }
    if (IN(L2_ATT)) { phase_attention(F, BIG, F1, F2, (char*)lds_raw); SEAM(L2_ATT); }
    if (IN(L2_CMB)) { phase_diffcombine(F, F1, F2, args.in[19], args.in[20], A2); SEAM(L2_CMB); }
    if (IN(L2_OUT)) { const float* mod = MOD + (size_t)2 * 3 * NMOD; pg8::Gemm g{A2, (const bf16_t*)(ws + WS_DFOUT_T), D, D, D}; pg8::Sched2D S{34, D / 256, F.G, cu, D, D, 0}; pg8::EpiResid E{XR, mod + 2 * D};
        pg8::gemm_phase<pg8::EpiResid, pg8::Sched2D, true>(F.lds, g, S, E); SEAM(L2_OUT); }
    FFN_PHASES(2, L2_FMOD, L2_FIN, L2_FOUT, 0)

    if (IN(L3_MOD)) { const float* mod = MOD + (size_t)3 * 3 * NMOD; phase_modulate(F, XR, args.in[6] + 3 * D, mod + 0 * D, mod + 1 * D, H, false); SEAM(L3_MOD); }
    if (IN(L3_IN)) { pg8::Gemm g{H, (const bf16_t*)(ws + WS_GLIN_T), D, D, D}; pg8::Sched2D S{34, 25, F.G, cu, D, D, 0}; pg8::EpiGla E{BIG, (float*)(ws + G_GD)};
        pg8::gemm_phase<pg8::EpiGla, pg8::Sched2D, true>(F.lds, g, S, E); SEAM(L3_IN); }
    if (IN(L3_G1)) { phase_gla_pre(F, BIG, (const float*)(ws + G_GD), args.in[23], args.in[24], ws); SEAM(L3_G1); }
    if (IN(L3_G2)) { phase_gla_scan(F, ws, F1, F2); SEAM(L3_G2); }
    if (IN(L3_FSH)) { phase_gla_finish(F, F1, F2, BIG, args.in[25], A2); SEAM(L3_FSH); }
    if (IN(L3_OUT)) { const float* mod = MOD + (size_t)3 * 3 * NMOD; pg8::Gemm g{A2, (const bf16_t*)(ws + WS_GLOUT_T), D, D, D}; pg8::Sched2D S{32, D / 256, F.G, cu, D, D, 1}; pg8::EpiResid E{XR, mod + 2 * D};
        pg8::gemm_phase<pg8::EpiResid, pg8::Sched2D, true>(F.lds, g, S, E); SEAM(L3_OUT); }
    FFN_PHASES(3, L3_FMOD, L3_FIN, L3_FOUT, 1)

    if (IN(PH_FINAL)) { phase_final(F, XR, args.in[10], args.out); }
#undef IN
#undef SEAM
}
#ifndef MK_ONE_LAUNCH
#define MK_ONE_LAUNCH 1
#endif
extern "C" void kernel_launch(void* const* d_in, const int* in_sizes, int n_in, void* d_out, int out_size, void* d_ws, size_t ws_size, hipStream_t st) {
    static int grid = 0;
    if (grid == 0) {
        int dev = 0, cus = 0;
        if (hipGetDevice(&dev) != hipSuccess || hipDeviceGetAttribute(&cus, hipDeviceAttributeMultiprocessorCount, dev) != hipSuccess) { fprintf(stderr, "device query failed\n"); grid = -1; return; }
        if (hipFuncSetAttribute((const void*)mk_fwd, hipFuncAttributeMaxDynamicSharedMemorySize, LDS_BYTES) != hipSuccess) { fprintf(stderr, "hipFuncSetAttribute failed\n"); grid = -1; return; }
        if (WS_END_MK > ws_size) { fprintf(stderr, "ws too small: need %zu have %zu\n", (size_t)WS_END_MK, ws_size); grid = -1; return; }
        grid = cus;
    }
    if (grid < 0) return;
    unsigned char* wsb = (unsigned char*)d_ws;
    (void)hipMemsetAsync(wsb + WS_CTL, 0, CTL_ZERO_BYTES, st);
    Args a{};
    for (int i = 0; i < 27; ++i) a.in[i] = (const float*)d_in[i];
    a.out = (float*)d_out; a.ws = wsb;
    if (MK_ONE_LAUNCH) { a.ph_lo = 0; a.ph_hi = NPH; a.li = 0; hipLaunchKernelGGL(mk_fwd, dim3(grid), dim3(NWAVES * 64), LDS_BYTES, st, a); }
    else for (int p = 0; p < NPH; ++p) { a.ph_lo = p; a.ph_hi = p + 1; a.li = p; hipLaunchKernelGGL(mk_fwd, dim3(grid), dim3(NWAVES * 64), LDS_BYTES, st, a); }
}
```

Measured before the change: 5.340 ms.

## Pad FFN buffers, split-K ctx residual GEMMs, fuse diff-attention combine, add rep knobs

Pads the FFN hidden and W_out leading dimension to DFF+64 so strided rows stop hitting the same cache channels. It adds a split-K schedule with fp32 partial outputs for the thin context-row residual GEMMs, and the partials are summed inside the next modulate phase. The differential attention and combine phases are replaced by a single fused attention2 phase, with the softmax scale folded into the Q RoPE epilogue and a new rescale threshold. REP_* knobs are added that can run phases or tiles twice, apparently for timing. It costs extra workspace, new partial-buffer traffic and more complicated cross-phase dependencies.

```diff
diff --git a/kernel.hip b/kernel.hip
--- a/kernel.hip
+++ b/kernel.hip
@@ -4,6 +4,7 @@
 #include <stdint.h>
 constexpr int D = 2048, BATCH = 2, SEQ = 4096, CTX = 256, RB = SEQ + CTX, M = BATCH * RB, DFF = 8192;
 constexpr int NMOD = 6 * D;
+constexpr int LDH = DFF + 64;
 #define LAS __attribute__((address_space(3)))
 #define GAS __attribute__((address_space(1)))
 typedef unsigned short bf16_t;
@@ -40,9 +41,9 @@
     pm = fm + ((wgid % nig) % gsz); pn = (wgid % nig) / gsz; return true;
 }
 struct Sched2D {
-    int nM, nN, G, c, lda, ldb, skip_ctx;
+    int nM, nN, G, c, lda, ldb, skip_ctx, rep = 1;
     __device__ __forceinline__ bool next(int i, Unit& u) const {
-        int pm, pn; if (!static_tile(i, G, c, nM, nN, pm, pn)) return false;
+        int pm, pn; if (!static_tile(rep == 2 ? (i >> 1) : i, G, c, nM, nN, pm, pn)) return false;
         if (skip_ctx) pm += (pm >= 16) ? 1 : 0;
         u.pm = pm; u.pn = pn; u.z = 0; u.aoff = (size_t)pm * BM * lda * 2; u.boff = (size_t)pn * BM * ldb * 2; return true;
     }
@@ -223,8 +224,8 @@
     bf16_t* PB; bf16_t* PBc;
     __device__ __forceinline__ void operator()(const f32x4 (&acc)[2][2][4][2], const Unit& u, int wr, int wc, int fr, int fq) const {
         const int b = u.z & 1, g = (u.z >> 1) & 3, ctx = u.z >> 3;
-        const int ldc = ctx ? 512 : 8192;
-        bf16_t* base = (ctx ? PBc + (size_t)b * 2048 * 512 : PB + (size_t)b * 2048 * 8192) + (size_t)(g * 512 + (u.pm & 1) * 256) * ldc + (u.pm >> 1) * (ctx ? 256 : 4096) + u.pn * BM;
+        const int ldc = ctx ? 512 : LDH;
+        bf16_t* base = (ctx ? PBc + (size_t)b * 2048 * 512 : PB + (size_t)b * 2048 * LDH) + (size_t)(g * 512 + (u.pm & 1) * 256) * ldc + (u.pm >> 1) * (ctx ? 256 : 4096) + u.pn * BM;
         const int row0 = wr * 64 + fr, col0 = wc * 32 + 8 * fq;
 #pragma unroll
         for (int ai = 0; ai < 2; ++ai)
@@ -237,11 +238,11 @@
     }
 };
 struct SchedPosL {
-    int G, c;
+    int G, c, rep = 1;
     __device__ __forceinline__ bool next(int i, Unit& u) const {
-        int pm, pn; if (!static_tile(i, G, c, 32, 8, pm, pn)) return false;
+        int pm, pn; if (!static_tile(rep == 2 ? (i >> 1) : i, G, c, 32, 8, pm, pn)) return false;
         const int b = pm >> 4; pm &= 15;
-        u.pm = b * 17 + pm; u.pn = pn; u.z = b; u.aoff = (size_t)pm * BM * 8192 * 2; u.boff = ((size_t)b * 2048 + pn * BM) * 8192 * 2; return true;
+        u.pm = b * 17 + pm; u.pn = pn; u.z = b; u.aoff = (size_t)pm * BM * LDH * 2; u.boff = ((size_t)b * 2048 + pn * BM) * LDH * 2; return true;
     }
 };
 struct SchedPosC {
@@ -260,12 +261,14 @@
         const int rloc = wr * 64 + fr, col0 = u.pn * BM + wc * 32 + 8 * fq;
         const int mr = mrow_of_tile(u.pm); const bool dorope = (u.pn < 16) && (mr != 2);
         const int b = u.pm >= 17 ? 1 : 0, t0 = (u.pm - 17 * b) * BM; const int i0 = wc * 16 + 4 * fq;
+        const float qs = (u.pn < 8) ? 0.12751743074602448f : 1.f;
 #pragma unroll
         for (int ai = 0; ai < 2; ++ai)
 #pragma unroll
             for (int m = 0; m < 4; ++m) { const int rl = rloc + ai * HALF + m * 16; bf16_t* rowp = O + (size_t)(u.pm * BM + rl) * 6144 + col0;
                 f32x4 cs = {1.f, 1.f, 1.f, 1.f}, sn = {0.f, 0.f, 0.f, 0.f};
                 if (dorope) { const int pos = t0 + rl; cs = *(const f32x4*)(rope + (size_t)pos * 64 + i0); sn = *(const f32x4*)(rope + (size_t)4096 * 64 + (size_t)pos * 64 + i0); }
+                cs = cs * qs; sn = sn * qs;
 #pragma unroll
                 for (int bj = 0; bj < 2; ++bj) { const f32x4 v0 = acc[ai][bj][m][0], v1 = acc[ai][bj][m][1];
                     const float e0 = v0[0] * cs[0] - v0[1] * sn[0], o0 = v0[0] * sn[0] + v0[1] * cs[0];
@@ -292,6 +295,32 @@
                     u32x4 w; w.x = cvt_pk_bf16(v0[0], v0[1]); w.y = cvt_pk_bf16(v0[2], v0[3]); w.z = cvt_pk_bf16(v1[0], v1[1]); w.w = cvt_pk_bf16(v1[2], v1[3]);
                     *(u32x4*)(rowp + bj * HALF) = w;
                     if (bj == 0 && gd) { *(f32x4*)(GD + (size_t)row * 32 + 8 * fq) = v0; *(f32x4*)(GD + (size_t)row * 32 + 8 * fq + 4) = v1; } } }
+    }
+};
+
+struct SchedCtxSplit {
+    int nN, KS, G, c, lda, ldb, kpiece;
+    __device__ __forceinline__ bool next(int i, Unit& u) const {
+        const int L = i * G + c; if (L >= 2 * nN * KS) return false;
+        const int ks = L / (2 * nN), rem = L % (2 * nN), bt = rem / nN, pn = rem % nN;
+        u.pm = bt ? 33 : 16; u.pn = pn; u.z = ks | (bt << 8);
+        u.aoff = ((size_t)u.pm * BM * lda + (size_t)ks * kpiece) * 2; u.boff = ((size_t)pn * BM * ldb + (size_t)ks * kpiece) * 2; return true;
+    }
+};
+struct EpiPartial {
+    static constexpr bool PERM = false;
+    float* PB;
+    __device__ __forceinline__ void operator()(const f32x4 (&acc)[2][2][4][2], const Unit& u, int wr, int wc, int fr, int fq) const {
+        const int ks = u.z & 255, bt = u.z >> 8;
+        float* base = PB + ((size_t)ks * 512 + bt * 256 + wr * 64 + fr) * D + u.pn * BM + wc * 32 + 4 * fq;
+#pragma unroll
+        for (int ai = 0; ai < 2; ++ai)
+#pragma unroll
+            for (int m = 0; m < 4; ++m) { float* rowp = base + (size_t)(ai * HALF + m * 16) * D;
+#pragma unroll
+                for (int bj = 0; bj < 2; ++bj)
+#pragma unroll
+                    for (int n = 0; n < 2; ++n) *(f32x4*)(rowp + bj * HALF + n * 16) = acc[ai][bj][m][n]; }
     }
 };
 }
@@ -361,7 +390,7 @@
 constexpr size_t WS_MOD = 1 * MiB;
 constexpr size_t WS_WIN_T = 4 * MiB;
 constexpr size_t WS_WOUT_T = WS_WIN_T + 128 * MiB;
-constexpr size_t WS_FNO_T = WS_WOUT_T + 128 * MiB;
+constexpr size_t WS_FNO_T = WS_WOUT_T + 130 * MiB;
 constexpr size_t WS_GMIN_T = WS_FNO_T + 8 * MiB;
 constexpr size_t WS_GMOUT_T = WS_GMIN_T + 16 * MiB;
 constexpr size_t WS_DFIN_T = WS_GMOUT_T + 8 * MiB;
@@ -370,13 +399,13 @@
 constexpr size_t WS_GLOUT_T = WS_GLIN_T + 25 * MiB;
 constexpr size_t WS_TC = WS_GLOUT_T + 8 * MiB;
 constexpr size_t WS_PT = WS_TC + 1 * MiB;
-constexpr size_t WS_PC = WS_PT + 64 * MiB;
+constexpr size_t WS_PC = WS_PT + 65 * MiB;
 constexpr size_t WS_ROPE = WS_PC + 1 * MiB;
 constexpr size_t WS_GMWS = WS_ROPE + 2 * MiB;
 constexpr size_t WS_XR = WS_GMWS + 1 * MiB;
 constexpr size_t WS_H = WS_XR + 68 * MiB;
 constexpr size_t WS_BIG = WS_H + 34 * MiB;
-constexpr size_t WS_A2 = WS_BIG + 136 * MiB;
+constexpr size_t WS_A2 = WS_BIG + 138 * MiB;
 constexpr size_t WS_F1 = WS_A2 + 34 * MiB;
 constexpr size_t WS_F2 = WS_F1 + 68 * MiB;
 constexpr size_t WS_LNS = WS_F1;
@@ -417,10 +446,11 @@
     LDS_WAIT(); asm volatile("" ::: "memory");
 }
 template <int MAP>
-__device__ __forceinline__ void transpose_all(Frame& F, const float* W, int K, int N, bf16_t* WT) {
+__device__ __forceinline__ void transpose_all(Frame& F, const float* W, int K, int N, bf16_t* WT, int ldt = 0) {
+    if (ldt == 0) ldt = K;
     LAS float* scr = (LAS float*)(F.lds + F.wave * 16384);
     const int gw = F.vcu * NWAVES + F.wave, NGW = F.G * NWAVES, nitems = (K / 64) * (N / 32);
-    for (int it = gw; it < nitems; it += NGW) transpose_item<MAP>(W, K, N, WT, K, scr, it, F.lane);
+    for (int it = gw; it < nitems; it += NGW) transpose_item<MAP>(W, K, N, WT, ldt, scr, it, F.lane);
 }
 
 __device__ __forceinline__ void phase_prologue(Frame& F, const Args& a) {
@@ -461,7 +491,7 @@
     }
     for (int l = 0; l < 4; ++l) {
         transpose_all<0>(F, a.in[8] + (size_t)l * D * DFF, D, DFF, (bf16_t*)(ws + WS_WIN_T) + (size_t)l * DFF * D);
-        transpose_all<0>(F, a.in[9] + (size_t)l * DFF * D, DFF, D, (bf16_t*)(ws + WS_WOUT_T) + (size_t)l * DFF * D);
+        transpose_all<0>(F, a.in[9] + (size_t)l * DFF * D, DFF, D, (bf16_t*)(ws + WS_WOUT_T) + (size_t)l * LDH * D, LDH);
     }
     transpose_all<0>(F, a.in[11], D, D, (bf16_t*)(ws + WS_FNO_T));
     transpose_all<0>(F, a.in[12], D, 4096, (bf16_t*)(ws + WS_GMIN_T));
@@ -483,7 +513,7 @@
 #pragma unroll
             for (int e = 0; e < 8; e += 2) { float s0, c0, s1, c1; sincospif((float)((k * (n0 + e)) & 4095) * (1.f / 2048.f), &s0, &c0); sincospif((float)((k * (n0 + e + 1)) & 4095) * (1.f / 2048.f), &s1, &c1);
                 w[e >> 1] = isn ? pk2(-s0, -s1) : pk2(c0, c1); }
-            *(u32x4*)(PT + (size_t)k * 8192 + j0) = (u32x4){w[0], w[1], w[2], w[3]};
+            *(u32x4*)(PT + (size_t)k * LDH + j0) = (u32x4){w[0], w[1], w[2], w[3]};
         }
         for (int i = gt; i < 1024 * 512 / 8; i += NT) {
             const int r = i >> 6, c0 = (i & 63) * 8; const bool isn = r >= 512; const int rr = r & 511; unsigned w[4];
@@ -510,15 +540,29 @@
     }
 }
 
-__device__ __forceinline__ void phase_modulate(Frame& F, const float* X, const float* g, const float* shift, const float* scale, bf16_t* H, bool skip_ctx) {
+__device__ __forceinline__ void phase_modulate(Frame& F, float* X, const float* g, const float* shift, const float* scale, bf16_t* H, bool skip_ctx, const float* pend = nullptr, int pend_ks = 0, const float* pgate = nullptr) {
     const int gw = F.vcu * NWAVES + F.wave, NGW = F.G * NWAVES, lane = F.lane;
     for (int row = gw; row < M; row += NGW) {
         const int mr = mrow_of_tile(row >> 8);
         if (skip_ctx && mr == 2) continue;
-        const f32x4* xr = (const f32x4*)(X + (size_t)row * D) + lane;
+        f32x4* xr = (f32x4*)(X + (size_t)row * D) + lane;
         f32x4 v[8]; float s = 0.f;
 #pragma unroll
-        for (int j = 0; j < 8; ++j) { v[j] = xr[64 * j]; s += (v[j].x * v[j].x + v[j].y * v[j].y) + (v[j].z * v[j].z + v[j].w * v[j].w); }
+        for (int j = 0; j < 8; ++j) v[j] = xr[64 * j];
+        if (pend && mr == 2) {
+            const int b = row >= RB ? 1 : 0, cr = b * 256 + (row - b * RB - SEQ);
+            f32x4 ps[8];
+#pragma unroll
+            for (int j = 0; j < 8; ++j) ps[j] = (f32x4){0.f, 0.f, 0.f, 0.f};
+            for (int ks = 0; ks < pend_ks; ++ks) { const f32x4* pp = (const f32x4*)(pend + ((size_t)ks * 512 + cr) * D) + lane;
+#pragma unroll
+                for (int j = 0; j < 8; ++j) ps[j] = ps[j] + pp[64 * j]; }
+            const f32x4* pg4 = (const f32x4*)(pgate + (size_t)2 * NMOD) + lane;
+#pragma unroll
+            for (int j = 0; j < 8; ++j) { v[j] = v[j] + pg4[64 * j] * ps[j]; xr[64 * j] = v[j]; }
+        }
+#pragma unroll
+        for (int j = 0; j < 8; ++j) s += (v[j].x * v[j].x + v[j].y * v[j].y) + (v[j].z * v[j].z + v[j].w * v[j].w);
         const float r = rsqrtf(wave_sum(s) * (1.f / D) + 1e-6f);
         const f32x4* g4 = (const f32x4*)g + lane; const f32x4* sc4 = (const f32x4*)(scale + (size_t)mr * NMOD) + lane; const f32x4* sh4 = (const f32x4*)(shift + (size_t)mr * NMOD) + lane;
         u32x2* o8 = (u32x2*)(H + (size_t)row * D) + lane;
@@ -601,174 +645,140 @@
         if (lane < 32) *(f32x2*)(LNS + (size_t)row * 64 + lane * 2) = lane == 0 ? (f32x2){s, q} : (f32x2){0.f, 0.f};
     }
 }
-namespace attn {
+namespace attn2 {
 using bf16 = unsigned short;
-using f32x8  = __attribute__((ext_vector_type(8))) float;
-constexpr int D_ = 128, NW = 8, QBLK = 32, KVBLK = 64;
-constexpr float SCALE = 0.088388347648318440f;
-constexpr float THR = 8.f;
-constexpr size_t SHM_V = KVBLK * D_ * 2, SHM_K = KVBLK * D_ * 2, SHM_ATTN = 2 * SHM_V + 2 * SHM_K + NW * 64 * 4;
+constexpr float THR2 = 11.5f;
 #define KSWZ(row, colB) ((row) * 256 + ((colB) ^ (((row) & 7) << 4)))
 #define SBAR() __builtin_amdgcn_sched_barrier(0)
 __device__ __forceinline__ int crow(int r, int hi) { return (r & 3) + 8 * (r >> 2) + 4 * hi; }
 __device__ __forceinline__ unsigned cvtpk(float lo, float hi) { unsigned r; asm volatile("v_cvt_pk_bf16_f32 %0, %1, %2" : "=v"(r) : "v"(lo), "v"(hi)); return r; }
-__device__ __forceinline__ bf16x8 ld8(const bf16* p) { return *reinterpret_cast<const bf16x8*>(p); }
-
-__device__ __forceinline__ void partialSM(f32x16& p0, f32x16& p1, float& m_reg, float& mn, float& alpha) {
-  constexpr float C = SCALE * 1.4426950408889634f;
-  float pmax = p0[0]; for (int r = 1; r < 16; ++r) pmax = fmaxf(pmax, p0[r]); for (int r = 0; r < 16; ++r) pmax = fmaxf(pmax, p1[r]);
-  { auto rr = __builtin_amdgcn_permlane32_swap(__float_as_uint(pmax), __float_as_uint(pmax), false, false);
-    pmax = fmaxf(__uint_as_float(rr[0]), __uint_as_float(rr[1])); }
-  if (__builtin_expect(__all(pmax - m_reg <= THR / SCALE), 1)) { mn = m_reg; alpha = 1.f; }
-  else { mn = fmaxf(m_reg, pmax); alpha = __builtin_amdgcn_exp2f((m_reg - mn) * C); m_reg = mn; }
-  float mnC = -mn * C;
-  for (int r = 0; r < 16; ++r) p0[r] = fmaf(p0[r], C, mnC); for (int r = 0; r < 16; ++r) p1[r] = fmaf(p1[r], C, mnC);
-  for (int r = 0; r < 16; ++r) p0[r] = __builtin_amdgcn_exp2f(p0[r]);
-}
-__device__ __forceinline__ void finishSM(f32x16& p0, f32x16& p1, float alpha, float& l_reg, bf16x8& pa0, bf16x8& pa1, bf16x8& pa2, bf16x8& pa3) {
-  for (int r = 0; r < 16; ++r) p1[r] = __builtin_amdgcn_exp2f(p1[r]);
-  float ps = 0; for (int r = 0; r < 16; ++r) ps += p0[r]; for (int r = 0; r < 16; ++r) ps += p1[r];
-  { auto rr = __builtin_amdgcn_permlane32_swap(__float_as_uint(ps), __float_as_uint(ps), false, false);
-    ps = __uint_as_float(rr[0]) + __uint_as_float(rr[1]); }
-  l_reg = l_reg * alpha + ps;
-#define PK4(P, BASE, OUT) do { unsigned a0 = cvtpk(P[BASE + 0], P[BASE + 1]), a1 = cvtpk(P[BASE + 2], P[BASE + 3]);   \
-    unsigned b0 = cvtpk(P[BASE + 4], P[BASE + 5]), b1 = cvtpk(P[BASE + 6], P[BASE + 7]);                              \
-    auto r0 = __builtin_amdgcn_permlane32_swap(a0, b0, false, false); auto r1 = __builtin_amdgcn_permlane32_swap(a1, b1, false, false); \
-    u32x4 w = {r0[0], r1[0], r0[1], r1[1]}; OUT = *reinterpret_cast<bf16x8*>(&w); } while (0)
-  PK4(p0, 0, pa0); PK4(p0, 8, pa1); PK4(p1, 0, pa2); PK4(p1, 8, pa3);
-#undef PK4
-}
-__device__ __forceinline__ void qkt(f32x16& p0, f32x16& p1, const bf16* Ks, const bf16x8* qr, int r32, int hi) {
-  p0 = f32x16{}; p1 = f32x16{};
-  for (int d0 = 0; d0 < 8; ++d0) { int cb = (d0 * 16 + hi * 8) * 2;
-    bf16x8 b0 = *reinterpret_cast<const bf16x8*>((const char*)Ks + KSWZ(r32, cb));
-    bf16x8 b1 = *reinterpret_cast<const bf16x8*>((const char*)Ks + KSWZ(32 + r32, cb));
-    p0 = __builtin_amdgcn_mfma_f32_32x32x16_bf16(b0, qr[d0], p0, 0, 0, 0);
-    p1 = __builtin_amdgcn_mfma_f32_32x32x16_bf16(b1, qr[d0], p1, 0, 0, 0); }
-}
-__device__ __forceinline__ int v_st(int k, int c) { const int kk = (k & ~0xC) | ((k & 4) << 1) | ((k & 8) >> 1); return ((kk >> 3) * 4 + (c >> 5)) * 512 + ((kk & 7) * 32 + (c & 31)) * 2; }
 __device__ __forceinline__ int v_rd_base(int lane) { return ((lane & 3) << 3) | (((lane >> 2) & 3) << 6) | (((lane >> 4) & 1) << 5) | (((lane >> 5) & 1) << 8); }
-constexpr int v_rd_off(int d0, int ks, int half) { return d0 * 512 + ks * 4096 + half * 2048; }
+constexpr int v_rd_off(int d0, int ks, int half) { return (d0 >> 2) * 16384 + (d0 & 3) * 512 + ks * 4096 + half * 2048; }
 template <int OFF> __device__ __forceinline__ s16x4 tr_read(int vb) {
   s16x4 r; asm volatile("ds_read_b64_tr_b16 %0, %1 offset:%2" : "=&v"(r) : "v"(vb), "i"(OFF) : "memory"); return r;
 }
-template <int D0> __device__ __forceinline__ void pv_one(f32x16& od, int vb, bf16x8 pa0, bf16x8 pa1, bf16x8 pa2, bf16x8 pa3) {
-  const s16x4 l0 = tr_read<v_rd_off(D0, 0, 0)>(vb), h0 = tr_read<v_rd_off(D0, 0, 1)>(vb), l1 = tr_read<v_rd_off(D0, 1, 0)>(vb), h1 = tr_read<v_rd_off(D0, 1, 1)>(vb);
-  const s16x4 l2 = tr_read<v_rd_off(D0, 2, 0)>(vb), h2 = tr_read<v_rd_off(D0, 2, 1)>(vb), l3 = tr_read<v_rd_off(D0, 3, 0)>(vb), h3 = tr_read<v_rd_off(D0, 3, 1)>(vb);
+template <int D0, int HF> __device__ __forceinline__ void pv_half(f32x16& od, int vb, bf16x8 paA, bf16x8 paB) {
+  const s16x4 l0 = tr_read<v_rd_off(D0, 2 * HF, 0)>(vb), h0 = tr_read<v_rd_off(D0, 2 * HF, 1)>(vb), l1 = tr_read<v_rd_off(D0, 2 * HF + 1, 0)>(vb), h1 = tr_read<v_rd_off(D0, 2 * HF + 1, 1)>(vb);
   asm volatile("s_waitcnt lgkmcnt(0)" ::: "memory"); SBAR();
 #define PK(L, H) (bf16x8){L[0], L[1], L[2], L[3], H[0], H[1], H[2], H[3]}
-  od = __builtin_amdgcn_mfma_f32_32x32x16_bf16(pa0, PK(l0, h0), od, 0, 0, 0);
-  od = __builtin_amdgcn_mfma_f32_32x32x16_bf16(pa1, PK(l1, h1), od, 0, 0, 0);
-  od = __builtin_amdgcn_mfma_f32_32x32x16_bf16(pa2, PK(l2, h2), od, 0, 0, 0);
-  od = __builtin_amdgcn_mfma_f32_32x32x16_bf16(pa3, PK(l3, h3), od, 0, 0, 0);
+  od = __builtin_amdgcn_mfma_f32_32x32x16_bf16(paA, PK(l0, h0), od, 0, 0, 0);
+  od = __builtin_amdgcn_mfma_f32_32x32x16_bf16(paB, PK(l1, h1), od, 0, 0, 0);
 #undef PK
 }
-__device__ __forceinline__ void pv_d0(f32x16* o, int vb, bf16x8 pa0, bf16x8 pa1, bf16x8 pa2, bf16x8 pa3) {
-  pv_one<0>(o[0], vb, pa0, pa1, pa2, pa3); pv_one<1>(o[1], vb, pa0, pa1, pa2, pa3); pv_one<2>(o[2], vb, pa0, pa1, pa2, pa3); pv_one<3>(o[3], vb, pa0, pa1, pa2, pa3);
-}
-template <int LDQ, int LDK, int LDO>
-__device__ __forceinline__ void attn_dense_body(const bf16* __restrict__ Qb, const bf16* __restrict__ Kh, const bf16* __restrict__ Vh, float* __restrict__ Ob, int seq, char* lds) {
-  const int tid = threadIdx.x, wid = tid >> 6, lane = tid & 63, r32 = lane & 31, hi = lane >> 5;
-  bf16* V_lds = (bf16*)lds; bf16* K_lds = (bf16*)(lds + 2 * SHM_V);
-  float* ws = (float*)(lds + 2 * SHM_V + 2 * SHM_K) + wid * 64; float* li_l = ws; float* al_l = ws + 32;
-  float m_reg = -1e30f, l_reg = 0; f32x16 o[4] = {}; bf16x8 qr[8];
-  const bf16* Qw = Qb + (long)(wid * QBLK + r32) * LDQ + hi * 8;
-#pragma unroll
-  for (int d0 = 0; d0 < 8; ++d0) qr[d0] = ld8(Qw + d0 * 16);
-  const int sr = tid >> 4, sc = (tid & 15) * 8, vst0 = v_st(sr, sc), vst1 = v_st(32 + sr, sc);
-  const int vb0 = (int)(uintptr_t)V_lds + v_rd_base(lane);
-  struct { bf16x8 vs0, vs1, ks0, ks1; } sr_[2];
-#define SLOAD(i, k0) do { sr_[i].vs0 = ld8(&Vh[(long)((k0) + sr) * LDK + sc]); sr_[i].vs1 = ld8(&Vh[(long)((k0) + 32 + sr) * LDK + sc]); \
-    sr_[i].ks0 = ld8(&Kh[(long)((k0) + sr) * LDK + sc]); sr_[i].ks1 = ld8(&Kh[(long)((k0) + 32 + sr) * LDK + sc]); } while (0)
-#define SWRITE(b, i) do { *(bf16x8*)((char*)V_lds + (b) * SHM_V + vst0) = sr_[i].vs0;          \
-    *(bf16x8*)((char*)V_lds + (b) * SHM_V + vst1) = sr_[i].vs1; int kc = sc * 2;               \
-    *(bf16x8*)((char*)K_lds + (b) * SHM_K + KSWZ(sr, kc)) = sr_[i].ks0;                       \
-    *(bf16x8*)((char*)K_lds + (b) * SHM_K + KSWZ(32 + sr, kc)) = sr_[i].ks1; } while (0)
-#define SWAIT() asm volatile("s_waitcnt vmcnt(4)" ::: "memory")
-#define RESC(a) do { if (__any((a) < 1.f)) { if (hi == 0) al_l[r32] = (a); asm volatile("s_waitcnt lgkmcnt(0)" ::: "memory"); \
-    for (int d = 0; d < 4; ++d) for (int r = 0; r < 16; ++r) o[d][r] *= al_l[crow(r, hi)]; } } while (0)
-  f32x16 pA0, pA1, pB0, pB1; float mnA, mnB, alA, alB; bf16x8 pa0, pa1, pa2, pa3; const int NT = seq / KVBLK;
-  constexpr int SE = 0, SO = 1;
-  SLOAD(SE, 0); asm volatile("s_waitcnt vmcnt(0)" ::: "memory"); SWRITE(0, SE); __syncthreads();
-  qkt(pA0, pA1, K_lds, qr, r32, hi); partialSM(pA0, pA1, m_reg, mnA, alA);
-  SLOAD(SO, KVBLK); if (2 < NT) SLOAD(SE, 2 * KVBLK);
-  SWAIT(); SWRITE(1, SO); __syncthreads();
-  for (int j = 1; j + 1 < NT; j += 2) {
-    SBAR(); qkt(pB0, pB1, (bf16*)((char*)K_lds + SHM_K), qr, r32, hi);
-    finishSM(pA0, pA1, alA, l_reg, pa0, pa1, pa2, pa3); SBAR();
-    SLOAD(SO, (j + 2) * KVBLK); SBAR();
-    pv_d0(o, vb0, pa0, pa1, pa2, pa3); partialSM(pB0, pB1, m_reg, mnB, alB);
-    __syncthreads(); SWAIT(); SWRITE(0, SE);
-    RESC(alB); __syncthreads();
-    SBAR(); qkt(pA0, pA1, K_lds, qr, r32, hi);
-    finishSM(pB0, pB1, alB, l_reg, pa0, pa1, pa2, pa3); SBAR();
-    if (j + 3 < NT) SLOAD(SE, (j + 3) * KVBLK); SBAR();
-    pv_d0(o, vb0 + (int)SHM_V, pa0, pa1, pa2, pa3); partialSM(pA0, pA1, m_reg, mnA, alA);
-    __syncthreads(); SWAIT(); SWRITE(1, SO);
-    RESC(alA); __syncthreads();
+__device__ __forceinline__ void unit(const bf16* __restrict__ Qb, const bf16* __restrict__ Kb, const bf16* __restrict__ Vb, bf16* __restrict__ Ob, int seq, float lam, const float* __restrict__ gsub, LAS unsigned char* lds) {
+  const int tid = threadIdx.x, wid = __builtin_amdgcn_readfirstlane(tid >> 6), lane = tid & 63, r32 = lane & 31, hi = lane >> 5, comp = wid >> 2, wq = wid & 3;
+  LAS float* wsf = (LAS float*)(lds + 131072) + wid * 64;
+  float m_reg = -1e30f, l_reg = 0.f; f32x16 o[8] = {}; bf16x8 qr[8];
+  { const bf16* Qw = Qb + (long)(wq * 32 + r32) * 6144 + comp * 128 + hi * 8;
+#pragma unroll
+    for (int d0 = 0; d0 < 8; ++d0) qr[d0] = *reinterpret_cast<const bf16x8*>(Qw + d0 * 16); }
+  const int mat = wid >> 1; const bf16* sbase = (mat < 2) ? Kb + mat * 128 : Vb + (mat - 2) * 128;
+  unsigned s0; int dodd;
+  if (mat < 2) { const int ce = ((lane & 15) ^ (lane >> 4)) * 8; s0 = (unsigned)(((wid & 1) * 32 + (lane >> 4)) * 6144 + ce); dodd = (ce & 32) ? -32 : 32; }
+  else { s0 = (unsigned)(((wid & 1) * 32 + ((lane >> 4) & 1) * 8 + ((lane >> 2) & 3)) * 6144 + (lane >> 5) * 32 + (lane & 3) * 8); dodd = 64; }
+  const int rstep1 = (mat < 2) ? 4 * 6144 : 0, rstepV2 = (mat < 2) ? 0 : 4 * 6144, rstepV4 = (mat < 2) ? 0 : 16 * 6144;
+#define SOFF(i) (s0 + (unsigned)((i) * rstep1 + (((i) >> 1) & 1) * rstepV2 + (((i) >> 2) & 1) * rstepV4 + ((i) & 1) * dodd))
+#define ISSUE(t, buf) do { const bf16* _s = sbase + (long)(t) * 64 * 6144; _Pragma("unroll") for (int _i = 0; _i < 8; ++_i) \
+    __builtin_amdgcn_global_load_lds((const unsigned*)(_s + SOFF(_i)), (LAS unsigned*)(lds + (buf) * 65536 + wid * 8192 + _i * 1024), 16, 0, 0); } while (0)
+  int kbase[4];
+#pragma unroll
+  for (int q = 0; q < 4; ++q) kbase[q] = r32 * 256 + ((q * 32 + hi * 16) ^ ((r32 & 7) << 4));
+  const int NT = seq >> 6;
+  ISSUE(0, 0); asm volatile("s_waitcnt vmcnt(0)" ::: "memory"); __syncthreads();
+  for (int j = 0; j < NT; ++j) {
+    const int buf = j & 1;
+    if (j + 1 < NT) ISSUE(j + 1, buf ^ 1);
+    const LAS unsigned char* Ks = lds + buf * 65536 + comp * 16384;
+    const int vb = (int)(uintptr_t)(lds + buf * 65536 + 32768) + v_rd_base(lane);
+#pragma unroll
+    for (int hf = 0; hf < 2; ++hf) {
+      f32x16 p = {};
+#pragma unroll
+      for (int d0 = 0; d0 < 8; ++d0) { const bf16x8 b0 = *reinterpret_cast<const LAS bf16x8*>(Ks + kbase[d0 & 3] + (d0 >> 2) * 128 + hf * 8192);
+        p = __builtin_amdgcn_mfma_f32_32x32x16_bf16(b0, qr[d0], p, 0, 0, 0); }
+      float pmax = p[0];
+#pragma unroll
+      for (int r = 1; r < 16; ++r) pmax = fmaxf(pmax, p[r]);
+      { auto rr = __builtin_amdgcn_permlane32_swap(__float_as_uint(pmax), __float_as_uint(pmax), false, false); pmax = fmaxf(__uint_as_float(rr[0]), __uint_as_float(rr[1])); }
+      float mn, alpha;
+      if (__builtin_expect(__all(pmax - m_reg <= THR2), 1)) { mn = m_reg; alpha = 1.f; }
+      else { mn = fmaxf(m_reg, pmax); alpha = __builtin_amdgcn_exp2f(m_reg - mn); m_reg = mn; }
+      float ps = 0.f;
+#pragma unroll
+      for (int r = 0; r < 16; ++r) { p[r] = __builtin_amdgcn_exp2f(p[r] - mn); ps += p[r]; }
+      { auto rr = __builtin_amdgcn_permlane32_swap(__float_as_uint(ps), __float_as_uint(ps), false, false); ps = __uint_as_float(rr[0]) + __uint_as_float(rr[1]); }
+      l_reg = l_reg * alpha + ps;
+      bf16x8 paA, paB;
+#define PK4(P, BASE, OUT) do { unsigned a0 = cvtpk(P[BASE + 0], P[BASE + 1]), a1 = cvtpk(P[BASE + 2], P[BASE + 3]);   \
+      unsigned b0_ = cvtpk(P[BASE + 4], P[BASE + 5]), b1_ = cvtpk(P[BASE + 6], P[BASE + 7]);                              \
+      auto r0 = __builtin_amdgcn_permlane32_swap(a0, b0_, false, false); auto r1 = __builtin_amdgcn_permlane32_swap(a1, b1_, false, false); \
+      u32x4 w_ = {r0[0], r1[0], r0[1], r1[1]}; OUT = *reinterpret_cast<bf16x8*>(&w_); } while (0)
+      PK4(p, 0, paA); PK4(p, 8, paB);
+#undef PK4
+      if (__any(alpha < 1.f)) { if (hi == 0) wsf[r32] = alpha; asm volatile("s_waitcnt lgkmcnt(0)" ::: "memory");
+#pragma unroll
+        for (int d = 0; d < 8; ++d)
+#pragma unroll
+          for (int r = 0; r < 16; ++r) o[d][r] *= wsf[crow(r, hi)]; }
+      if (hf == 0) { pv_half<0, 0>(o[0], vb, paA, paB); pv_half<1, 0>(o[1], vb, paA, paB); pv_half<2, 0>(o[2], vb, paA, paB); pv_half<3, 0>(o[3], vb, paA, paB);
+                     pv_half<4, 0>(o[4], vb, paA, paB); pv_half<5, 0>(o[5], vb, paA, paB); pv_half<6, 0>(o[6], vb, paA, paB); pv_half<7, 0>(o[7], vb, paA, paB); }
+      else         { pv_half<0, 1>(o[0], vb, paA, paB); pv_half<1, 1>(o[1], vb, paA, paB); pv_half<2, 1>(o[2], vb, paA, paB); pv_half<3, 1>(o[3], vb, paA, paB);
+                     pv_half<4, 1>(o[4], vb, paA, paB); pv_half<5, 1>(o[5], vb, paA, paB); pv_half<6, 1>(o[6], vb, paA, paB); pv_half<7, 1>(o[7], vb, paA, paB); }
+    }
+    asm volatile("s_waitcnt vmcnt(0)" ::: "memory"); __syncthreads();
   }
-  SBAR(); qkt(pB0, pB1, (bf16*)((char*)K_lds + SHM_K), qr, r32, hi);
-  finishSM(pA0, pA1, alA, l_reg, pa0, pa1, pa2, pa3); SBAR();
-  pv_d0(o, vb0, pa0, pa1, pa2, pa3); partialSM(pB0, pB1, m_reg, mnB, alB);
-  __syncthreads(); RESC(alB);
-  finishSM(pB0, pB1, alB, l_reg, pa0, pa1, pa2, pa3); SBAR();
-  pv_d0(o, vb0 + (int)SHM_V, pa0, pa1, pa2, pa3);
-  if (hi == 0) li_l[r32] = l_reg; asm volatile("s_waitcnt lgkmcnt(0)" ::: "memory");
-  float rli[16];
-#pragma unroll
-  for (int r = 0; r < 16; ++r) rli[r] = __builtin_amdgcn_rcpf(li_l[crow(r, hi)]);
-  float* Ow = Ob + (long)(wid * QBLK) * LDO;
-#pragma unroll
-  for (int r = 0; r < 16; ++r) { int orow = crow(r, hi);
-    for (int d0 = 0; d0 < 4; ++d0) Ow[(long)orow * LDO + d0 * 32 + r32] = o[d0][r] * rli[r]; }
+#undef ISSUE
+#undef SOFF
+  if (hi == 0) wsf[r32] = l_reg; asm volatile("s_waitcnt lgkmcnt(0)" ::: "memory");
+  LAS float* X = (LAS float*)(lds + wq * 32768);
+  if (comp == 1) {
+#pragma unroll
+    for (int r = 0; r < 16; ++r) { const float ri = __builtin_amdgcn_rcpf(wsf[crow(r, hi)]);
+#pragma unroll
+      for (int d = 0; d < 8; ++d) X[crow(r, hi) * 256 + d * 32 + r32] = o[d][r] * ri; }
+  }
   __syncthreads();
-#undef SLOAD
-#undef SWRITE
-#undef SWAIT
-#undef RESC
+  if (comp == 0) {
+#pragma unroll
+    for (int r = 0; r < 16; ++r) { const float ri = __builtin_amdgcn_rcpf(wsf[crow(r, hi)]);
+#pragma unroll
+      for (int d = 0; d < 8; ++d) { LAS float* xp = X + crow(r, hi) * 256 + d * 32 + r32; *xp = o[d][r] * ri - lam * (*xp); } }
+    asm volatile("s_waitcnt lgkmcnt(0)" ::: "memory");
+    const int row = lane >> 1, half = lane & 1; const LAS float* xr = X + row * 256 + half * 128; float ssq = 0.f;
+#pragma unroll 8
+    for (int i = 0; i < 32; ++i) { const f32x4 v = *(const LAS f32x4*)(xr + ((i + row) & 31) * 4); ssq += (v.x * v.x + v.y * v.y) + (v.z * v.z + v.w * v.w); }
+    ssq += __shfl_xor(ssq, 1);
+    const float sc = rsqrtf(ssq * (1.f / 256.f) + 1e-6f) * (1.f - 0.47071301834358414f);
+    bf16* orow = Ob + (long)(wq * 32 + row) * 2048 + half * 128;
+#pragma unroll 4
+    for (int i = 0; i < 16; ++i) { const int c8 = ((i + row) & 15) * 8; const f32x4 v0 = *(const LAS f32x4*)(xr + c8), v1 = *(const LAS f32x4*)(xr + c8 + 4);
+      const f32x4 g0 = *(const f32x4*)(gsub + half * 128 + c8), g1 = *(const f32x4*)(gsub + half * 128 + c8 + 4);
+      *(u32x4*)(orow + c8) = (u32x4){cvtpk(v0.x * sc * g0.x, v0.y * sc * g0.y), cvtpk(v0.z * sc * g0.z, v0.w * sc * g0.w), cvtpk(v1.x * sc * g1.x, v1.y * sc * g1.y), cvtpk(v1.z * sc * g1.z, v1.w * sc * g1.w)}; }
+  }
+  __syncthreads();
 }
 #undef KSWZ
 #undef SBAR
 }
 
-__device__ __forceinline__ void phase_attention(Frame& F, const bf16_t* QKV, float* O0, float* O1, char* lds) {
-    for (int L = (int)blockIdx.x; L < 1088; L += F.G) {
-        int b, h, comp, vh, qb, seq; long krow0, qrow0;
-        if (L < 1024) { qb = L & 15; vh = (L >> 4) & 1; comp = (L >> 5) & 1; h = (L >> 6) & 7; b = L >> 9; seq = RB; krow0 = (long)b * RB; qrow0 = krow0 + qb * 256; }
-        else { const int r = L - 1024; vh = r & 1; comp = (r >> 1) & 1; h = (r >> 2) & 7; b = r >> 5; seq = CTX; krow0 = (long)b * RB + SEQ; qrow0 = krow0; }
-        const bf16_t* Q = QKV + qrow0 * 6144 + h * 256 + comp * 128;
-        const bf16_t* K = QKV + krow0 * 6144 + 2048 + h * 256 + comp * 128;
-        const bf16_t* V = QKV + krow0 * 6144 + 4096 + h * 256 + vh * 128;
-        float* O = (comp ? O1 : O0) + qrow0 * 2048 + h * 256 + vh * 128;
-        attn::attn_dense_body<6144, 6144, 2048>(Q, K, V, O, seq, lds);
-    }
-}
-__device__ __forceinline__ void phase_diffcombine(Frame& F, const float* O0, const float* O1, const float* lamv, const float* g, bf16_t* OUT) {
-    const int gw = F.vcu * NWAVES + F.wave, NGW = F.G * NWAVES, lane = F.lane;
-    constexpr float LAM_INIT = 0.47071301834358414f;
+__device__ __forceinline__ void phase_attention2(Frame& F, const bf16_t* QKV, const float* lamv, const float* gsub, bf16_t* OUT, int rep = 1) {
+    const int lane = F.lane;
     const float d0 = wave_sum(lamv[lane] * lamv[128 + lane] + lamv[64 + lane] * lamv[192 + lane]);
     const float d1 = wave_sum(lamv[256 + lane] * lamv[384 + lane] + lamv[320 + lane] * lamv[448 + lane]);
-    const float lam = expf(d0) - expf(d1) + LAM_INIT;
-    const f32x4 g4 = *(const f32x4*)(g + 4 * lane) * (1.f - LAM_INIT);
-    for (int row = gw; row < M; row += NGW) {
-#pragma unroll
-        for (int h = 0; h < 8; ++h) {
-            const f32x4 a = *(const f32x4*)(O0 + (size_t)row * D + h * 256 + 4 * lane), bq = *(const f32x4*)(O1 + (size_t)row * D + h * 256 + 4 * lane);
-            const f32x4 o = a - bq * lam;
-            const float ss = wave_sum((o.x * o.x + o.y * o.y) + (o.z * o.z + o.w * o.w));
-            const float r = rsqrtf(ss * (1.f / 256.f) + 1e-6f);
-            const f32x4 y = o * r * g4;
-            u32x2 w; w.x = cvt_pk_bf16(y.x, y.y); w.y = cvt_pk_bf16(y.z, y.w);
-            *(u32x2*)(OUT + (size_t)row * D + h * 256 + 4 * lane) = w;
-        }
+    const float lam = expf(d0) - expf(d1) + 0.47071301834358414f;
+    for (int it = 0;; ++it) { const int L = (it / rep) * F.G + (int)blockIdx.x; if (L >= 544) break;
+        int b, h, seq; long krow0, qrow0;
+        if (L < 512) { const int qb = L & 31; h = (L >> 5) & 7; b = L >> 8; seq = RB; krow0 = (long)b * RB; qrow0 = krow0 + qb * 128; }
+        else { const int r = L - 512; const int qb = r & 1; h = (r >> 1) & 7; b = r >> 4; seq = CTX; krow0 = (long)b * RB + SEQ; qrow0 = krow0 + qb * 128; }
+        attn2::unit(QKV + qrow0 * 6144 + h * 256, QKV + krow0 * 6144 + 2048 + h * 256, QKV + krow0 * 6144 + 4096 + h * 256, OUT + qrow0 * 2048 + h * 256, seq, lam, gsub, F.lds);
     }
 }
 constexpr size_t G_QD = WS_G1, G_KT = WS_G1 + 34 * MiB, G_VT = WS_G1 + 68 * MiB, G_ATT = WS_G1 + 102 * MiB, G_DEC = WS_G1 + 111 * MiB, G_GD = WS_G1 + 113 * MiB;
-__device__ __forceinline__ void phase_gla_pre(Frame& F, const bf16_t* P, const float* GD, const float* wup, const float* bgate, unsigned char* ws) {
+__device__ __forceinline__ void phase_gla_pre(Frame& F, const bf16_t* P, const float* GD, const float* wup, const float* bgate, unsigned char* ws, int rep = 1) {
     LAS bf16_t* QDs = (LAS bf16_t*)(F.lds); LAS bf16_t* KIs = (LAS bf16_t*)(F.lds + 33792); LAS float* gds = (LAS float*)(F.lds + 67584); LAS float* tot = (LAS float*)(F.lds + 71680);
     bf16_t* QD = (bf16_t*)(ws + G_QD); bf16_t* KT = (bf16_t*)(ws + G_KT); bf16_t* VT = (bf16_t*)(ws + G_VT); bf16_t* ATT = (bf16_t*)(ws + G_ATT); float* DEC = (float*)(ws + G_DEC);
     const int tid = F.tid, lane = F.lane, w = F.wave, d = tid & 255, th = tid >> 8;
-    for (int unit = F.vcu; unit < 1088; unit += F.G) {
+    for (int it = 0;; ++it) { const int unit = (it / rep) * F.G + F.vcu; if (unit >= 1088) break;
         const int dir = unit & 1, h = (unit >> 1) & 3, uidx = unit >> 3; const int b = uidx >= 68 ? 1 : 0, c = uidx - 68 * b; const bool isctx = c >= 64;
         const size_t row0 = (size_t)b * RB + (size_t)c * 64;
         { const int t = tid >> 3, r2 = (tid & 7) * 2; const f32x2 gv = *(const f32x2*)(GD + (row0 + t) * 32 + dir * 16 + r2); gds[t * 16 + r2] = gv.x; gds[t * 16 + r2 + 1] = gv.y; }
@@ -838,12 +848,12 @@
         __syncthreads();
     }
 }
-__device__ __forceinline__ void phase_gla_scan(Frame& F, unsigned char* ws, float* O0, float* O1) {
+__device__ __forceinline__ void phase_gla_scan(Frame& F, unsigned char* ws, float* O0, float* O1, int rep = 1) {
     LAS bf16_t* QDs = (LAS bf16_t*)(F.lds); LAS bf16_t* KTs = (LAS bf16_t*)(F.lds + 33792); LAS bf16_t* VTs = (LAS bf16_t*)(F.lds + 70656); LAS bf16_t* ATs = (LAS bf16_t*)(F.lds + 75264);
     LAS float* DECs = (LAS float*)(F.lds + 84480); LAS float* PART = (LAS float*)(F.lds + 85504);
     const bf16_t* QD = (const bf16_t*)(ws + G_QD); const bf16_t* KT = (const bf16_t*)(ws + G_KT); const bf16_t* VT = (const bf16_t*)(ws + G_VT); const bf16_t* ATT = (const bf16_t*)(ws + G_ATT); const float* DEC = (const float*)(ws + G_DEC);
     const int tid = F.tid, lane = F.lane, w = F.wave, l32 = lane & 31, hi = lane >> 5;
-    for (int L = (int)blockIdx.x; L < 256; L += F.G) {
+    for (int it = 0;; ++it) { const int L = (it / rep) * F.G + (int)blockIdx.x; if (L >= 256) break;
         const int slice = L & 15, combo = L >> 4, dir = combo & 1, h = (combo >> 1) & 3, b = combo >> 3;
         float* Od = dir ? O1 : O0;
         f32x16 S = {};
@@ -944,60 +954,86 @@
     XcdBarrier bar; bar.bar = F.ctl + args.li * XCD_BAR_WORDS; bar.x = 0; bar.st = F.MISC + 8;
     if (hi - lo > 1) bar = xcd_barrier_post(F.ctl + args.li * XCD_BAR_WORDS, F.MISC + 8);
 #define IN(k) (lo <= (k) && (k) < hi)
-#define SEAM(k) do { if (IN(k) && IN((k) + 1)) xcd_barrier(bar); } while (0)
+#ifndef REP_BAR
+#define REP_BAR 1
+#endif
+#define SEAM(k) do { if (IN(k) && IN((k) + 1)) { xcd_barrier(bar); if (REP_BAR == 2) xcd_barrier(bar); } } while (0)
+#ifndef REP_POS
+#define REP_POS 1
+#endif
+#ifndef REP_FIN
+#define REP_FIN 1
+#endif
+#ifndef REP_MIXIN
+#define REP_MIXIN 1
+#endif
+#ifndef REP_ATT
+#define REP_ATT 1
+#endif
+#ifndef REP_G1
+#define REP_G1 1
+#endif
+#ifndef REP_G2
+#define REP_G2 1
+#endif
+#ifndef REP_PRO
+#define REP_PRO 1
+#endif
+#ifndef REP_THIN
+#define REP_THIN 1
+#endif
     float* XR = (float*)(ws + WS_XR); const float* MOD = (const float*)(ws + WS_MOD);
     bf16_t* H = (bf16_t*)(ws + WS_H); bf16_t* BIG = (bf16_t*)(ws + WS_BIG);
     const int cu = (int)blockIdx.x;
 
-    if (IN(PH_PRO)) { phase_prologue(F, args); SEAM(PH_PRO); }
-
+    if (IN(PH_PRO)) { phase_prologue(F, args); if (REP_PRO == 2) { VM_WAIT(); __syncthreads(); phase_prologue(F, args); } SEAM(PH_PRO); }
+
+#define KS_OUT 8
+#define KS_FOUT 16
+    float* PEND = (float*)(ws + WS_F1);
+#define RESID_GEMM(Aptr, Btptr, KK, LD, GATE, KS, SKIPC) do { \
+        { pg8::Gemm g{Aptr, Btptr, LD, LD, KK}; pg8::Sched2D S{32, D / 256, F.G, cu, LD, LD, 1}; pg8::EpiResid E{XR, GATE}; pg8::gemm_phase<pg8::EpiResid, pg8::Sched2D, true>(F.lds, g, S, E); } \
+        if (!(SKIPC)) { pg8::Gemm g{Aptr, Btptr, LD, LD, (KK) / (KS)}; pg8::SchedCtxSplit S{D / 256, KS, F.G, (F.G - 1 - cu), LD, LD, (KK) / (KS)}; pg8::EpiPartial E{PEND}; pg8::gemm_phase<pg8::EpiPartial, pg8::SchedCtxSplit, true>(F.lds, g, S, E); } } while (0)
 #define FFN_PHASES(l, P_FMOD, P_FIN, P_FOUT, SKIPC) \
-    if (IN(P_FMOD)) { const float* mod = MOD + (size_t)(l) * 3 * NMOD; phase_modulate(F, XR, args.in[7] + (l) * D, mod + 3 * D, mod + 4 * D, H, SKIPC); SEAM(P_FMOD); } \
-    if (IN(P_FIN)) { pg8::Gemm g{H, (const bf16_t*)(ws + WS_WIN_T) + (size_t)(l) * DFF * D, D, D, D}; pg8::Sched2D S{(SKIPC) ? 32 : 34, DFF / 256, F.G, cu, D, D, SKIPC}; \
-        pg8::EpiBf16<2> E{BIG, DFF, 1.f}; pg8::gemm_phase<pg8::EpiBf16<2>, pg8::Sched2D, true>(F.lds, g, S, E); SEAM(P_FIN); } \
-    if (IN(P_FOUT)) { const float* mod = MOD + (size_t)(l) * 3 * NMOD; pg8::Gemm g{BIG, (const bf16_t*)(ws + WS_WOUT_T) + (size_t)(l) * DFF * D, DFF, DFF, DFF}; \
-        pg8::Sched2D S{(SKIPC) ? 32 : 34, D / 256, F.G, cu, DFF, DFF, SKIPC}; pg8::EpiResid E{XR, mod + 5 * D}; \
-        pg8::gemm_phase<pg8::EpiResid, pg8::Sched2D, true>(F.lds, g, S, E); SEAM(P_FOUT); }
-
+    if (IN(P_FMOD)) { const float* mod = MOD + (size_t)(l) * 3 * NMOD; phase_modulate(F, XR, args.in[7] + (l) * D, mod + 3 * D, mod + 4 * D, H, SKIPC, (SKIPC) ? nullptr : PEND, KS_OUT, mod + 2 * D); if (REP_THIN == 2) { VM_WAIT(); __syncthreads(); phase_modulate(F, XR, args.in[7] + (l) * D, mod + 3 * D, mod + 4 * D, H, SKIPC); } SEAM(P_FMOD); } \
+    if (IN(P_FIN)) { pg8::Gemm g{H, (const bf16_t*)(ws + WS_WIN_T) + (size_t)(l) * DFF * D, D, D, D}; pg8::Sched2D S{(SKIPC) ? 32 : 34, DFF / 256, F.G, cu, D, D, SKIPC, REP_FIN}; \
+        pg8::EpiBf16<2> E{BIG, LDH, 1.f}; pg8::gemm_phase<pg8::EpiBf16<2>, pg8::Sched2D, true>(F.lds, g, S, E); SEAM(P_FIN); } \
+    if (IN(P_FOUT)) { const float* mod = MOD + (size_t)(l) * 3 * NMOD; RESID_GEMM(BIG, (const bf16_t*)(ws + WS_WOUT_T) + (size_t)(l) * LDH * D, DFF, LDH, mod + 5 * D, KS_FOUT, SKIPC); SEAM(P_FOUT); }
 
     bf16_t* A2 = (bf16_t*)(ws + WS_A2);
     if (IN(L0_MOD)) { phase_modulate(F, XR, args.in[6] + 0 * D, MOD + 0 * D, MOD + 1 * D, H, false); SEAM(L0_MOD); }
-    if (IN(L0_CH)) { pg8::Gemm g{(const bf16_t*)(ws + WS_TC), H, 512, D, 512}; pg8::SchedChan S{F.G, cu}; pg8::EpiChan E{BIG, BIG + (size_t)2 * 2048 * 8192};
+    if (IN(L0_CH)) { pg8::Gemm g{(const bf16_t*)(ws + WS_TC), H, 512, D, 512}; pg8::SchedChan S{F.G, cu}; pg8::EpiChan E{BIG, BIG + (size_t)2 * 2048 * LDH};
         pg8::gemm_phase<pg8::EpiChan, pg8::SchedChan, true>(F.lds, g, S, E); SEAM(L0_CH); }
     if (IN(L0_POS)) {
-        { pg8::Gemm g{(const bf16_t*)(ws + WS_PT), BIG, 8192, 8192, 8192}; pg8::SchedPosL S{F.G, cu}; pg8::EpiBf16<0> E{A2, D, 0.00069053396600248786f};
+        { pg8::Gemm g{(const bf16_t*)(ws + WS_PT), BIG, LDH, LDH, 8192}; pg8::SchedPosL S{F.G, cu, REP_POS}; pg8::EpiBf16<0> E{A2, D, 0.00069053396600248786f};
           pg8::gemm_phase<pg8::EpiBf16<0>, pg8::SchedPosL, true>(F.lds, g, S, E); }
-        { pg8::Gemm g{(const bf16_t*)(ws + WS_PC), BIG + (size_t)2 * 2048 * 8192, 512, 512, 512}; pg8::SchedPosC S{F.G, cu}; pg8::EpiBf16<0> E{A2, D, 0.0027621358640099515f};
+        { pg8::Gemm g{(const bf16_t*)(ws + WS_PC), BIG + (size_t)2 * 2048 * LDH, 512, 512, 512}; pg8::SchedPosC S{F.G, cu}; pg8::EpiBf16<0> E{A2, D, 0.0027621358640099515f};
           pg8::gemm_phase<pg8::EpiBf16<0>, pg8::SchedPosC, true>(F.lds, g, S, E); }
         SEAM(L0_POS); }
-    if (IN(L0_OUT)) { pg8::Gemm g{A2, (const bf16_t*)(ws + WS_FNO_T), D, D, D}; pg8::Sched2D S{34, D / 256, F.G, cu, D, D, 0}; pg8::EpiResid E{XR, MOD + 2 * D};
-        pg8::gemm_phase<pg8::EpiResid, pg8::Sched2D, true>(F.lds, g, S, E); SEAM(L0_OUT); }
+    if (IN(L0_OUT)) { RESID_GEMM(A2, (const bf16_t*)(ws + WS_FNO_T), D, D, MOD + 2 * D, KS_OUT, 0); SEAM(L0_OUT); }
     FFN_PHASES(0, L0_FMOD, L0_FIN, L0_FOUT, 0)
 
-    if (IN(L1_MOD)) { const float* mod = MOD + (size_t)1 * 3 * NMOD; phase_modulate(F, XR, args.in[6] + 1 * D, mod + 0 * D, mod + 1 * D, H, false); SEAM(L1_MOD); }
-    if (IN(L1_IN)) { pg8::Gemm g{H, (const bf16_t*)(ws + WS_GMIN_T), D, D, D}; pg8::Sched2D S{34, 16, F.G, cu, D, D, 0}; pg8::EpiGeluStats<true> E{BIG, 4096, (float*)(ws + WS_LNS)};
+    if (IN(L1_MOD)) { const float* mod = MOD + (size_t)1 * 3 * NMOD; phase_modulate(F, XR, args.in[6] + 1 * D, mod + 0 * D, mod + 1 * D, H, false, PEND, KS_FOUT, MOD + (size_t)0 * 3 * NMOD + 5 * D); SEAM(L1_MOD); }
+    if (IN(L1_IN)) { pg8::Gemm g{H, (const bf16_t*)(ws + WS_GMIN_T), D, D, D}; pg8::Sched2D S{34, 16, F.G, cu, D, D, 0, REP_MIXIN}; pg8::EpiGeluStats<true> E{BIG, 4096, (float*)(ws + WS_LNS)};
         pg8::gemm_phase<pg8::EpiGeluStats<true>, pg8::Sched2D, true>(F.lds, g, S, E); SEAM(L1_IN); }
-    if (IN(L1_SP)) { phase_spatial(F, BIG, (const float*)(ws + WS_LNS), args.in[13], args.in[14], (const bf16_t*)(ws + WS_GMWS), args.in[16], A2); SEAM(L1_SP); }
-    if (IN(L1_OUT)) { const float* mod = MOD + (size_t)1 * 3 * NMOD; pg8::Gemm g{A2, (const bf16_t*)(ws + WS_GMOUT_T), D, D, D}; pg8::Sched2D S{34, D / 256, F.G, cu, D, D, 0}; pg8::EpiResid E{XR, mod + 2 * D};
-        pg8::gemm_phase<pg8::EpiResid, pg8::Sched2D, true>(F.lds, g, S, E); SEAM(L1_OUT); }
+    if (IN(L1_SP)) { phase_spatial(F, BIG, (const float*)(ws + WS_LNS), args.in[13], args.in[14], (const bf16_t*)(ws + WS_GMWS), args.in[16], A2); if (REP_THIN == 2) phase_spatial(F, BIG, (const float*)(ws + WS_LNS), args.in[13], args.in[14], (const bf16_t*)(ws + WS_GMWS), args.in[16], A2); SEAM(L1_SP); }
+    if (IN(L1_OUT)) { const float* mod = MOD + (size_t)1 * 3 * NMOD; RESID_GEMM(A2, (const bf16_t*)(ws + WS_GMOUT_T), D, D, mod + 2 * D, KS_OUT, 0); SEAM(L1_OUT); }
     FFN_PHASES(1, L1_FMOD, L1_FIN, L1_FOUT, 0)
 
     float* F1 = (float*)(ws + WS_F1); float* F2 = (float*)(ws + WS_F2);
-    if (IN(L2_MOD)) { const float* mod = MOD + (size_t)2 * 3 * NMOD; phase_modulate(F, XR, args.in[6] + 2 * D, mod + 0 * D, mod + 1 * D, H, false); SEAM(L2_MOD); }
-    if (IN(L2_QKV)) { pg8::Gemm g{H, (const bf16_t*)(ws + WS_DFIN_T), D, D, D}; pg8::Sched2D S{34, 24, F.G, cu, D, D, 0}; pg8::EpiQKV E{BIG, (const float*)(ws + WS_ROPE)};
+    if (IN(L2_MOD)) { const float* mod = MOD + (size_t)2 * 3 * NMOD; phase_modulate(F, XR, args.in[6] + 2 * D, mod + 0 * D, mod + 1 * D, H, false, PEND, KS_FOUT, MOD + (size_t)1 * 3 * NMOD + 5 * D); SEAM(L2_MOD); }
+    if (IN(L2_QKV)) { pg8::Gemm g{H, (const bf16_t*)(ws + WS_DFIN_T), D, D, D}; pg8::Sched2D S{34, 24, F.G, cu, D, D, 0, REP_MIXIN}; pg8::EpiQKV E{BIG, (const float*)(ws + WS_ROPE)};
         pg8::gemm_phase<pg8::EpiQKV, pg8::Sched2D, true>(F.lds, g, S, E); SEAM(L2_QKV); }
-    if (IN(L2_ATT)) { phase_attention(F, BIG, F1, F2, (char*)lds_raw); SEAM(L2_ATT); }
-    if (IN(L2_CMB)) { phase_diffcombine(F, F1, F2, args.in[19], args.in[20], A2); SEAM(L2_CMB); }
-    if (IN(L2_OUT)) { const float* mod = MOD + (size_t)2 * 3 * NMOD; pg8::Gemm g{A2, (const bf16_t*)(ws + WS_DFOUT_T), D, D, D}; pg8::Sched2D S{34, D / 256, F.G, cu, D, D, 0}; pg8::EpiResid E{XR, mod + 2 * D};
-        pg8::gemm_phase<pg8::EpiResid, pg8::Sched2D, true>(F.lds, g, S, E); SEAM(L2_OUT); }
+    if (IN(L2_ATT)) { phase_attention2(F, BIG, args.in[19], args.in[20], A2, REP_ATT); SEAM(L2_ATT); }
+    if (IN(L2_OUT)) { const float* mod = MOD + (size_t)2 * 3 * NMOD; RESID_GEMM(A2, (const bf16_t*)(ws + WS_DFOUT_T), D, D, mod + 2 * D, KS_OUT, 0); SEAM(L2_OUT); }
     FFN_PHASES(2, L2_FMOD, L2_FIN, L2_FOUT, 0)
 
-    if (IN(L3_MOD)) { const float* mod = MOD + (size_t)3 * 3 * NMOD; phase_modulate(F, XR, args.in[6] + 3 * D, mod + 0 * D, mod + 1 * D, H, false); SEAM(L3_MOD); }
-    if (IN(L3_IN)) { pg8::Gemm g{H, (const bf16_t*)(ws + WS_GLIN_T), D, D, D}; pg8::Sched2D S{34, 25, F.G, cu, D, D, 0}; pg8::EpiGla E{BIG, (float*)(ws + G_GD)};
+    if (IN(L3_MOD)) { const float* mod = MOD + (size_t)3 * 3 * NMOD; phase_modulate(F, XR, args.in[6] + 3 * D, mod + 0 * D, mod + 1 * D, H, false, PEND, KS_FOUT, MOD + (size_t)2 * 3 * NMOD + 5 * D); SEAM(L3_MOD); }
+    if (IN(L3_IN)) { pg8::Gemm g{H, (const bf16_t*)(ws + WS_GLIN_T), D, D, D}; pg8::Sched2D S{34, 25, F.G, cu, D, D, 0, REP_MIXIN}; pg8::EpiGla E{BIG, (float*)(ws + G_GD)};
         pg8::gemm_phase<pg8::EpiGla, pg8::Sched2D, true>(F.lds, g, S, E); SEAM(L3_IN); }
-    if (IN(L3_G1)) { phase_gla_pre(F, BIG, (const float*)(ws + G_GD), args.in[23], args.in[24], ws); SEAM(L3_G1); }
-    if (IN(L3_G2)) { phase_gla_scan(F, ws, F1, F2); SEAM(L3_G2); }
-    if (IN(L3_FSH)) { phase_gla_finish(F, F1, F2, BIG, args.in[25], A2); SEAM(L3_FSH); }
+    if (IN(L3_G1)) { phase_gla_pre(F, BIG, (const float*)(ws + G_GD), args.in[23], args.in[24], ws, REP_G1); SEAM(L3_G1); }
+    if (IN(L3_G2)) { phase_gla_scan(F, ws, F1, F2, REP_G2); SEAM(L3_G2); }
+    if (IN(L3_FSH)) { phase_gla_finish(F, F1, F2, BIG, args.in[25], A2); if (REP_THIN == 2) phase_gla_finish(F, F1, F2, BIG, args.in[25], A2); SEAM(L3_FSH); }
     if (IN(L3_OUT)) { const float* mod = MOD + (size_t)3 * 3 * NMOD; pg8::Gemm g{A2, (const bf16_t*)(ws + WS_GLOUT_T), D, D, D}; pg8::Sched2D S{32, D / 256, F.G, cu, D, D, 1}; pg8::EpiResid E{XR, mod + 2 * D};
         pg8::gemm_phase<pg8::EpiResid, pg8::Sched2D, true>(F.lds, g, S, E); SEAM(L3_OUT); }
     FFN_PHASES(3, L3_FMOD, L3_FIN, L3_FOUT, 1)
```

After: 4.956 ms. 1.08x faster.
